# Optimization experiments

Hardware: AMD Instinct MI355X
Metric: run time of the kernel (lower is better)

## Reference

```python
"""Two layers of a hybrid diffusion / flow-matching trunk: a context-prefix pass and a denoising step that share all weights.

Layer 0 (even): multi-head latent attention (4 heads, low-rank compressed KV, decoupled 2-D axial rotary key) in parallel with a
  bidirectional RG-LRU (4 gate blocks). One combined input projection feeds both, and their outputs are concatenated into one output projection.
  This is followed by a PEER product-key expert channel mixer.
Layer 1 (odd): multi-scale centred pooling mixer (4 channel groups, windows 2/4/8/16), followed by a PEER channel mixer.
Every sub-layer uses pre-RMSNorm plus adaLN (shift, scale, gate) from SiLU(cond) through a per-layer linear map. A final RMSNorm is applied.
Context tokens use cond = c_ctx and read only context. Latent tokens use cond = c and read the cached context plus all latents.

Inputs:
  x_prompt       (BATCH, SEQ, D_MODEL)            context tokens of new requests
  x_sample       (DEC_BATCH, DEC_SEQ, D_MODEL)    noisy latent tokens, flattened grid of width GRID_W
  cache_ckv_l0   (DEC_BATCH, PAST_LEN, KV_LORA)   normalised compressed context KV of layer 0
  cache_krope_l0 (DEC_BATCH, PAST_LEN, QK_ROPE)   context decoupled rotary key of layer 0 (no position applied)
  state_lru_l0   (DEC_BATCH, 2, LRU_WIDTH)        final context RG-LRU states [forward, backward] of layer 0
  c              (DEC_BATCH, D_MODEL)             conditioning vectors of the denoising requests
  c_ctx          (D_MODEL,)                       learned context modulation vector
  followed by the weights.
Returns (y_prompt, y_sample, new_ckv_l0, new_krope_l0, new_lru_l0):
  y_prompt     (BATCH, SEQ, D_MODEL)
  y_sample     (DEC_BATCH, DEC_SEQ, D_MODEL)
  new_ckv_l0   (BATCH, SEQ, KV_LORA)
  new_krope_l0 (BATCH, SEQ, QK_ROPE)
  new_lru_l0   (BATCH, 2, LRU_WIDTH)
"""
import jax, jax.numpy as jnp
from jax import lax

D_MODEL = 1024
BATCH = 16
SEQ = 256
DEPTH = 2
DEC_BATCH = 8
DEC_SEQ = 2048
PAST_LEN = 256

GRID_W = 64
EPS = 1e-6
MLA_HEADS = 4
Q_LORA = 384
KV_LORA = 256
QK_NOPE = 128
QK_ROPE = 64
V_HEAD = 128
MLA_WIDTH = MLA_HEADS * V_HEAD
ROPE_BASE = 10000.0
Q_BLOCK = 128
LRU_WIDTH = 512
LRU_BLOCKS = 4
LRU_BLOCK = LRU_WIDTH // LRU_BLOCKS
CONV_W = 4
CONV_LEFT = 2
LRU_C = 8.0
IN_COLS = Q_LORA + KV_LORA + QK_ROPE + 2 * LRU_WIDTH
IN_SPLITS = (Q_LORA, Q_LORA + KV_LORA, Q_LORA + KV_LORA + QK_ROPE, Q_LORA + KV_LORA + QK_ROPE + LRU_WIDTH)
POOL_WINDOWS = (2, 4, 8, 16)
POOL_GROUP = D_MODEL // len(POOL_WINDOWS)
PEER_HEADS = 8
N_KEYS = 128
N_EXPERTS = N_KEYS * N_KEYS
PEER_DKEY = 256
PEER_TOPK = 16
PEER_CHUNK = 128


def rmsnorm(x, g):
    xf = x.astype(jnp.float32)
    y = xf * lax.rsqrt(jnp.mean(xf * xf, axis=-1, keepdims=True) + EPS)
    return (y * g.astype(jnp.float32)).astype(x.dtype)


def ada_params(cvec, w_mod, b_mod):
    m = jax.nn.silu(cvec) @ w_mod + b_mod
    return jnp.split(m[:, None, :], 6, axis=-1)


def axial_rope(n_tok):
    n_rows = n_tok // GRID_W
    rows = jnp.repeat(jnp.arange(n_rows, dtype=jnp.float32), GRID_W)
    cols = jnp.tile(jnp.arange(GRID_W, dtype=jnp.float32), n_rows)
    axis_dim = QK_ROPE // 2
    inv_freq = ROPE_BASE ** (-jnp.arange(0, axis_dim, 2, dtype=jnp.float32) / axis_dim)
    ang = jnp.concatenate([rows[:, None] * inv_freq, cols[:, None] * inv_freq], axis=-1)
    return jnp.cos(ang), jnp.sin(ang)


def apply_rope(x, cos, sin):
    xf = x.astype(jnp.float32)
    x1, x2 = xf[..., 0::2], xf[..., 1::2]
    rot = jnp.stack([x1 * cos - x2 * sin, x1 * sin + x2 * cos], axis=-1)
    return rot.reshape(x.shape).astype(x.dtype)


def mla_attention(q_nope, q_rope, k_nope, k_rope, v):
    B, Sq, H, _ = q_nope.shape
    nb = Sq // Q_BLOCK
    scale = (QK_NOPE + QK_ROPE) ** -0.5

    def to_blocks(t):
        return jnp.moveaxis(t.reshape(B, nb, Q_BLOCK, *t.shape[2:]), 1, 0)

    def one_block(qs):
        qn, qr = qs
        s = (jnp.einsum('bqhd,bkhd->bhqk', qn, k_nope).astype(jnp.float32)
             + jnp.einsum('bqhd,bkd->bhqk', qr, k_rope).astype(jnp.float32)) * scale
        p = jax.nn.softmax(s, axis=-1).astype(v.dtype)
        return jnp.einsum('bhqk,bkhd->bqhd', p, v)

    out = lax.map(one_block, (to_blocks(q_nope), to_blocks(q_rope)))
    return jnp.moveaxis(out, 0, 1).reshape(B, Sq, H * V_HEAD)


def depthwise_conv(x, w, b):
    S = x.shape[1]
    xp = jnp.pad(x, ((0, 0), (CONV_LEFT, CONV_W - 1 - CONV_LEFT), (0, 0)))
    y = xp[:, 0:S] * w[0]
    for k in range(1, CONV_W):
        y = y + xp[:, k:k + S] * w[k]
    return y + b


def rglru_coeffs(x, w_r, b_r, w_i, b_i, lam):
    B, S, _ = x.shape
    xf = x.astype(jnp.float32)
    xb = xf.reshape(B, S, LRU_BLOCKS, LRU_BLOCK)
    r = jax.nn.sigmoid(jnp.einsum('bsnc,ncd->bsnd', xb, w_r.astype(jnp.float32)).reshape(B, S, LRU_WIDTH) + b_r)
    i = jax.nn.sigmoid(jnp.einsum('bsnc,ncd->bsnd', xb, w_i.astype(jnp.float32)).reshape(B, S, LRU_WIDTH) + b_i)
    log_a = -LRU_C * r * jax.nn.softplus(-lam.astype(jnp.float32))
    a = jnp.exp(log_a)
    bx = jnp.sqrt(-jnp.expm1(2.0 * log_a)) * (i * xf)
    return a, bx


def linear_scan(a, bx, h0, reverse):
    def combine(l, r):
        a_l, b_l = l
        a_r, b_r = r
        return a_l * a_r, a_r * b_l + b_r
    A, Bc = lax.associative_scan(combine, (a, bx), axis=1, reverse=reverse)
    return A * h0[:, None, :] + Bc


def attn_lru_mixer(h, w_in, g_q, w_uq, g_kv, w_ukv, conv_w, conv_b, w_rg, b_rg, w_ig, b_ig, lam, w_o, ctx=None):
    B, S, _ = h.shape
    cq, ckv, krope, ux, ug = jnp.split(h @ w_in, IN_SPLITS, axis=-1)
    q = (rmsnorm(cq, g_q) @ w_uq).reshape(B, S, MLA_HEADS, QK_NOPE + QK_ROPE)
    q_nope, q_rope = q[..., :QK_NOPE], q[..., QK_NOPE:]
    ckv = rmsnorm(ckv, g_kv)
    if ctx is None:
        ckv_keys, krope_keys = ckv, krope
    else:
        ctx_ckv, ctx_krope, ctx_lru = ctx
        cos, sin = axial_rope(S)
        q_rope = apply_rope(q_rope, cos[:, None, :], sin[:, None, :])
        ckv_keys = jnp.concatenate([ctx_ckv.astype(ckv.dtype), ckv], axis=1)
        krope_keys = jnp.concatenate([ctx_krope.astype(krope.dtype), apply_rope(krope, cos, sin)], axis=1)
    Sk = ckv_keys.shape[1]
    kv = (ckv_keys @ w_ukv).reshape(B, Sk, MLA_HEADS, QK_NOPE + V_HEAD)
    attn = mla_attention(q_nope, q_rope, kv[..., :QK_NOPE], krope_keys, kv[..., QK_NOPE:])
    xc = depthwise_conv(ux, conv_w, conv_b)
    a_f, b_f = rglru_coeffs(xc, w_rg[0], b_rg[0], w_ig[0], b_ig[0], lam[0])
    a_b, b_b = rglru_coeffs(xc, w_rg[1], b_rg[1], w_ig[1], b_ig[1], lam[1])
    if ctx is None:
        h0_f = jnp.zeros((B, LRU_WIDTH), jnp.float32)
        h0_b = jnp.zeros((B, LRU_WIDTH), jnp.float32)
    else:
        h0_f = ctx_lru[:, 0].astype(jnp.float32)
        h0_b = ctx_lru[:, 1].astype(jnp.float32)
    h_f = linear_scan(a_f, b_f, h0_f, reverse=False)
    h_b = linear_scan(a_b, b_b, h0_b, reverse=True)
    rec = ((h_f + h_b) * jax.nn.gelu(ug.astype(jnp.float32))).astype(attn.dtype)
    out = jnp.concatenate([attn, rec], axis=-1) @ w_o
    if ctx is None:
        return out, (ckv, krope, jnp.stack([h_f[:, -1], h_b[:, 0]], axis=1))
    return out, None


def pool_mixer(h, w_pool, s_pool):
    B, S, _ = h.shape
    hf = h.astype(jnp.float32)
    cs = jnp.pad(jnp.cumsum(hf, axis=1), ((0, 0), (1, 0), (0, 0)))
    t = jnp.arange(S)
    outs = []
    for g, w in enumerate(POOL_WINDOWS):
        lo = jnp.clip(t - w // 2, 0, S)
        hi = jnp.clip(t + w - w // 2, 0, S)
        csg = cs[..., g * POOL_GROUP:(g + 1) * POOL_GROUP]
        mean = (csg[:, hi] - csg[:, lo]) / (hi - lo).astype(jnp.float32)[None, :, None]
        outs.append(mean - hf[..., g * POOL_GROUP:(g + 1) * POOL_GROUP])
    d = jnp.stack(outs, axis=2)
    y = jnp.einsum('bsgc,gcd->bsgd', d, w_pool.astype(jnp.float32)).reshape(B, S, D_MODEL)
    return (y * s_pool).astype(h.dtype)


def peer_ffn(h, w_q, sub_keys, u, v):
    B, S, D = h.shape
    xs = h.reshape((B * S) // PEER_CHUNK, PEER_CHUNK, D)
    half = PEER_DKEY // 2

    def chunk(xc):
        q = (xc @ w_q).reshape(PEER_CHUNK, PEER_HEADS, 2, half)
        s = jnp.einsum('thpc,hpnc->thpn', q, sub_keys).astype(jnp.float32)
        sv, si = lax.top_k(s, PEER_TOPK)
        cand = sv[..., 0, :, None] + sv[..., 1, None, :]
        cidx = si[..., 0, :, None] * N_KEYS + si[..., 1, None, :]
        fv, fi = lax.top_k(cand.reshape(PEER_CHUNK, PEER_HEADS, PEER_TOPK * PEER_TOPK), PEER_TOPK)
        eidx = jnp.take_along_axis(cidx.reshape(PEER_CHUNK, PEER_HEADS, PEER_TOPK * PEER_TOPK), fi, axis=-1)
        gates = jax.nn.softmax(fv, axis=-1)
        ue = jnp.take(u, eidx, axis=0)
        ve = jnp.take(v, eidx, axis=0)
        act = jax.nn.gelu(jnp.einsum('thkd,td->thk', ue, xc).astype(jnp.float32))
        return jnp.einsum('thk,thkd->td', (gates * act).astype(xc.dtype), ve)

    return lax.map(chunk, xs).reshape(B, S, D)


def setup_inputs(seed: int = 0) -> dict:
    key = jax.random.key(seed)
    ks = iter(jax.random.split(key, 64))

    def nrm(shape, s):
        return jax.random.normal(next(ks), shape, jnp.float32) * s

    def gain(n):
        return 1.0 + nrm((n,), 0.05)

    def lam_init():
        a_c = jax.random.uniform(next(ks), (2, LRU_WIDTH), jnp.float32, 0.9, 0.999)
        a = a_c ** (1.0 / LRU_C)
        return jnp.log(a) - jnp.log1p(-a)

    d_in = D_MODEL ** -0.5
    inp = {}
    inp['x_prompt'] = nrm((BATCH, SEQ, D_MODEL), 1.0)
    inp['x_sample'] = nrm((DEC_BATCH, DEC_SEQ, D_MODEL), 1.0)
    inp['cache_ckv_l0'] = nrm((DEC_BATCH, PAST_LEN, KV_LORA), 1.0)
    inp['cache_krope_l0'] = nrm((DEC_BATCH, PAST_LEN, QK_ROPE), 1.0)
    inp['state_lru_l0'] = nrm((DEC_BATCH, 2, LRU_WIDTH), 0.5)
    inp['c'] = nrm((DEC_BATCH, D_MODEL), 1.0)
    inp['c_ctx'] = nrm((D_MODEL,), 1.0)
    inp['w_mod_l0'] = nrm((D_MODEL, 6 * D_MODEL), 0.5 * d_in)
    inp['b_mod_l0'] = nrm((6 * D_MODEL,), 0.01)
    inp['w_mod_l1'] = nrm((D_MODEL, 6 * D_MODEL), 0.5 * d_in)
    inp['b_mod_l1'] = nrm((6 * D_MODEL,), 0.01)
    inp['g_mix_l0'] = gain(D_MODEL)
    inp['g_ffn_l0'] = gain(D_MODEL)
    inp['g_mix_l1'] = gain(D_MODEL)
    inp['g_ffn_l1'] = gain(D_MODEL)
    inp['w_in_l0'] = nrm((D_MODEL, IN_COLS), d_in)
    inp['g_q_l0'] = gain(Q_LORA)
    inp['w_uq_l0'] = nrm((Q_LORA, MLA_HEADS * (QK_NOPE + QK_ROPE)), Q_LORA ** -0.5)
    inp['g_kv_l0'] = gain(KV_LORA)
    inp['w_ukv_l0'] = nrm((KV_LORA, MLA_HEADS * (QK_NOPE + V_HEAD)), KV_LORA ** -0.5)
    inp['conv_w_l0'] = nrm((CONV_W, LRU_WIDTH), CONV_W ** -0.5)
    inp['conv_b_l0'] = nrm((LRU_WIDTH,), 0.01)
    inp['w_rg_l0'] = nrm((2, LRU_BLOCKS, LRU_BLOCK, LRU_BLOCK), LRU_BLOCK ** -0.5)
    inp['b_rg_l0'] = nrm((2, LRU_WIDTH), 0.01)
    inp['w_ig_l0'] = nrm((2, LRU_BLOCKS, LRU_BLOCK, LRU_BLOCK), LRU_BLOCK ** -0.5)
    inp['b_ig_l0'] = nrm((2, LRU_WIDTH), 0.01)
    inp['lam_l0'] = lam_init()
    inp['w_o_l0'] = nrm((MLA_WIDTH + LRU_WIDTH, D_MODEL), (MLA_WIDTH + LRU_WIDTH) ** -0.5)
    inp['w_pool_l1'] = nrm((len(POOL_WINDOWS), POOL_GROUP, POOL_GROUP), POOL_GROUP ** -0.5)
    inp['s_pool_l1'] = 1.0 + nrm((D_MODEL,), 0.1)
    for l in range(DEPTH):
        inp['peer_wq_l%d' % l] = nrm((D_MODEL, PEER_HEADS * PEER_DKEY), d_in)
        inp['peer_keys_l%d' % l] = nrm((PEER_HEADS, 2, N_KEYS, PEER_DKEY // 2), (PEER_DKEY // 2) ** -0.5)
        inp['peer_u_l%d' % l] = nrm((N_EXPERTS, D_MODEL), d_in)
        inp['peer_v_l%d' % l] = nrm((N_EXPERTS, D_MODEL), PEER_HEADS ** -0.5)
    inp['g_final'] = gain(D_MODEL)
    return inp


def reference(x_prompt, x_sample, cache_ckv_l0, cache_krope_l0, state_lru_l0, c, c_ctx,
              w_mod_l0, b_mod_l0, w_mod_l1, b_mod_l1,
              g_mix_l0, g_ffn_l0, g_mix_l1, g_ffn_l1,
              w_in_l0, g_q_l0, w_uq_l0, g_kv_l0, w_ukv_l0, conv_w_l0, conv_b_l0,
              w_rg_l0, b_rg_l0, w_ig_l0, b_ig_l0, lam_l0, w_o_l0,
              w_pool_l1, s_pool_l1,
              peer_wq_l0, peer_keys_l0, peer_u_l0, peer_v_l0,
              peer_wq_l1, peer_keys_l1, peer_u_l1, peer_v_l1,
              g_final):
    w_mod = (w_mod_l0, w_mod_l1)
    b_mod = (b_mod_l0, b_mod_l1)
    g_mix = (g_mix_l0, g_mix_l1)
    g_ffn = (g_ffn_l0, g_ffn_l1)
    even_mixers = ((w_in_l0, g_q_l0, w_uq_l0, g_kv_l0, w_ukv_l0, conv_w_l0, conv_b_l0,
                    w_rg_l0, b_rg_l0, w_ig_l0, b_ig_l0, lam_l0, w_o_l0),)
    odd_mixers = ((w_pool_l1, s_pool_l1),)
    peers = ((peer_wq_l0, peer_keys_l0, peer_u_l0, peer_v_l0),
             (peer_wq_l1, peer_keys_l1, peer_u_l1, peer_v_l1))

    def trunk(x, cvec, ctx_caches):
        new_state = []
        for layer in range(DEPTH):
            sh_m, sc_m, gt_m, sh_f, sc_f, gt_f = ada_params(cvec, w_mod[layer], b_mod[layer])
            h = rmsnorm(x, g_mix[layer]) * (1.0 + sc_m) + sh_m
            if layer % 2 == 0:
                ctx = None if ctx_caches is None else ctx_caches[layer // 2]
                mix, st = attn_lru_mixer(h, *even_mixers[layer // 2], ctx=ctx)
                if ctx is None:
                    new_state.append(st)
            else:
                mix = pool_mixer(h, *odd_mixers[layer // 2])
            x = x + gt_m * mix
            h = rmsnorm(x, g_ffn[layer]) * (1.0 + sc_f) + sh_f
            x = x + gt_f * peer_ffn(h, *peers[layer])
        return rmsnorm(x, g_final), new_state

    y_prompt, prompt_state = trunk(x_prompt, c_ctx[None, :], None)
    y_sample, _ = trunk(x_sample, c, ((cache_ckv_l0, cache_krope_l0, state_lru_l0),))
    new_ckv_l0, new_krope_l0, new_lru_l0 = prompt_state[0]
    return (y_prompt, y_sample, new_ckv_l0, new_krope_l0, new_lru_l0)
```

## Files before the change

### kernel.hip

```cpp
#include <hip/hip_runtime.h>
#include <hip/hip_cooperative_groups.h>
#include <cstdio>
#include <cstdint>
namespace cg = cooperative_groups;


typedef unsigned short bf16_t;
typedef unsigned char u8_t;
typedef float f32x16 __attribute__((ext_vector_type(16)));
typedef float f32x2 __attribute__((ext_vector_type(2)));
typedef unsigned u32x4 __attribute__((ext_vector_type(4)));
typedef float f32x4v __attribute__((ext_vector_type(4)));

#define T_TOK 20480
#define T_CTX 4096
#define R_KEYS 22528
#define NSTAGE 19
#define NTHR 512
#define NWV 8
#define LAS __attribute__((address_space(3)))

#define XB_TMO      128
#define XB_XCNT(j)  (256  + 64 * (j))
#define XB_XSUB(j)  (1280 + 64 * (j))
#define XB_XGEN(j)  (2304 + 64 * (j))
#define XB_TOP      3328
#define XB_TOPGEN   3392
#define XCD_BAR_WORDS 3456
#define XB_SPIN_CAP (1u << 22)
__device__ __forceinline__ unsigned xb_ld(unsigned* p)              { return __hip_atomic_load(p, __ATOMIC_RELAXED, __HIP_MEMORY_SCOPE_AGENT); }
__device__ __forceinline__ unsigned xb_add(unsigned* p, unsigned v) { return __hip_atomic_fetch_add(p, v, __ATOMIC_RELAXED, __HIP_MEMORY_SCOPE_AGENT); }
__device__ __forceinline__ unsigned xb_xcc_id() { return (unsigned)__builtin_amdgcn_s_getreg((3 << 11) | 20) & 0xFu; }
#define XB_SPIN(cond, bar) do { unsigned _sp = 0; while (cond) { __builtin_amdgcn_s_sleep(1); \
    if ((++_sp & 255u) == 0u) { if (xb_ld(&(bar)[XB_TMO])) break; if (_sp > XB_SPIN_CAP) { atomicAdd(&(bar)[XB_TMO], 1u); break; } } } } while (0)
struct XcdBarrier { unsigned* bar; unsigned x; volatile LAS unsigned* st; };
__device__ __forceinline__ XcdBarrier xcd_barrier_post(unsigned* bar, volatile LAS unsigned* st) {
    XcdBarrier b; b.bar = bar; b.x = xb_xcc_id(); b.st = st;
    if (threadIdx.x == 0) (void)xb_add(&bar[XB_XCNT(b.x)], 1u);
    return b;
}
__device__ __forceinline__ void xcd_barrier_complete(unsigned* bar, unsigned x, unsigned& nloc, unsigned& nx) {
    const unsigned G = gridDim.x * gridDim.y * gridDim.z;
    unsigned sum, cnt, mine, sp = 0u;
    for (;;) {
        sum = 0u; cnt = 0u; mine = 0u;
#pragma unroll
        for (unsigned j = 0; j < 16; ++j) { const unsigned c = xb_ld(&bar[XB_XCNT(j)]); sum += c; cnt += (c > 0u) ? 1u : 0u; mine = (j == x) ? c : mine; }
        if (sum == G) break;
        __builtin_amdgcn_s_sleep(1);
        if ((++sp & 255u) == 0u) { if (xb_ld(&bar[XB_TMO])) break; if (sp > XB_SPIN_CAP) { atomicAdd(&bar[XB_TMO], 1u); break; } }
    }
    nloc = mine > 0u ? mine : 1u; nx = cnt > 0u ? cnt : 1u;
}
__device__ __forceinline__ int tidx();
__device__ __forceinline__ void xcd_barrier(const XcdBarrier& b) {
    asm volatile("s_waitcnt vmcnt(0)" ::: "memory");
    __syncthreads();
    if (tidx() == 0) {
        unsigned* bar = b.bar;
        __builtin_amdgcn_s_waitcnt(0);
        unsigned nloc = b.st[0], nx = b.st[1];
        if (nloc == 0u) { xcd_barrier_complete(bar, b.x, nloc, nx); b.st[0] = nloc; b.st[1] = nx; }
        const unsigned old = xb_add(&bar[XB_XSUB(b.x)], 1u);
        const unsigned gen = old / nloc;
        if (old + 1u == (gen + 1u) * nloc) {
            __builtin_amdgcn_fence(__ATOMIC_RELEASE, "agent");
            asm volatile("s_waitcnt vmcnt(0)" ::: "memory");
            const unsigned og = xb_add(&bar[XB_TOP], 1u);
            const unsigned tg = og / nx;
            if (og + 1u == (tg + 1u) * nx) xb_add(&bar[XB_TOPGEN], 1u);
            else XB_SPIN(xb_ld(&bar[XB_TOPGEN]) == tg, bar);
            __builtin_amdgcn_fence(__ATOMIC_ACQUIRE, "agent");
            xb_add(&bar[XB_XGEN(b.x)], 1u);
            asm volatile("s_waitcnt vmcnt(0)" ::: "memory");
        } else {
            XB_SPIN(xb_ld(&bar[XB_XGEN(b.x)]) == gen, bar);
            __builtin_amdgcn_fence(__ATOMIC_ACQUIRE, "agent");
            asm volatile("s_waitcnt vmcnt(0)" ::: "memory");
        }
    }
    __syncthreads();
}

struct Params {
    const float *x_prompt, *x_sample, *cache_ckv, *cache_krope, *state_lru, *c, *c_ctx;
    const float *w_mod[2], *b_mod[2], *g_mix[2], *g_ffn[2];
    const float *w_in, *g_q, *w_uq, *g_kv, *w_ukv, *conv_w, *conv_b, *w_rg, *b_rg, *w_ig, *b_ig, *lam, *w_o, *w_pool, *s_pool;
    const float *peer_wq[2], *peer_keys[2], *peer_u[2], *peer_v[2];
    const float* g_final;
    float* out;
    unsigned* bar; float* mod; float* ropetab;
    bf16_t *wt_in, *wt_uq, *wt_ukv, *wt_gate, *wt_o, *wt_pool, *wt_pq[2], *keysb[2];
    u8_t *u8[2], *v8[2]; float *su[2], *sv[2];
    bf16_t *hbuf, *P, *cqn, *ckvk, *kropek, *xc, *ug, *q, *Kn, *vT, *bxb, *qp, *h3;
    float *a, *agg, *gates; int* eidx; bf16_t* xres;
    bf16_t* mix; float *zbuf, *wbuf; unsigned *hqh, *hql; float* hsc; float* spl; bf16_t* a1m;
};

extern __shared__ __attribute__((aligned(16))) unsigned char smem[];
#define WTAB_OFF (131072 + 64)
__device__ __forceinline__ int hw_wave_slot() { return (int)(__builtin_amdgcn_s_getreg(0x2804) & 63u); }
__device__ __forceinline__ void wtab_init() { if ((threadIdx.x & 63) == 0) ((volatile int*)(smem + WTAB_OFF))[hw_wave_slot()] = (int)(threadIdx.x >> 6); }
__device__ __forceinline__ int tidx() {
    const int w = __builtin_amdgcn_readfirstlane(((volatile int*)(smem + WTAB_OFF))[hw_wave_slot()]);
    return (w << 6) | (int)__builtin_amdgcn_mbcnt_hi(~0u, __builtin_amdgcn_mbcnt_lo(~0u, 0u));
}
__device__ __forceinline__ float bf2f(bf16_t v) { return __uint_as_float(((unsigned)v) << 16); }
typedef __bf16 bf16x2_t __attribute__((ext_vector_type(2)));
__device__ __forceinline__ bf16_t f2bf(float f) { return __builtin_bit_cast(unsigned short, (__bf16)f); }
__device__ __forceinline__ unsigned pack_bf16(float a, float b) { bf16x2_t v = {(__bf16)a, (__bf16)b}; return __builtin_bit_cast(unsigned, v); }
typedef unsigned u32x2 __attribute__((ext_vector_type(2)));
typedef int i32x4 __attribute__((ext_vector_type(4)));
#define DPP_F(v, ctrl) __int_as_float(__builtin_amdgcn_update_dpp(0, __float_as_int(v), ctrl, 0xf, 0xf, true))
__device__ __forceinline__ float wave_sum(float v) {
    v += DPP_F(v, 0xB1); v += DPP_F(v, 0x4E); v += DPP_F(v, 0x141); v += DPP_F(v, 0x128);
    u32x2 r = __builtin_amdgcn_permlane16_swap(__float_as_uint(v), __float_as_uint(v), false, false);
    v = __uint_as_float(r[0]) + __uint_as_float(r[1]);
    r = __builtin_amdgcn_permlane32_swap(__float_as_uint(v), __float_as_uint(v), false, false);
    return __uint_as_float(r[0]) + __uint_as_float(r[1]);
}
__device__ __forceinline__ float wave_max(float v) {
    v = fmaxf(v, DPP_F(v, 0xB1)); v = fmaxf(v, DPP_F(v, 0x4E)); v = fmaxf(v, DPP_F(v, 0x141)); v = fmaxf(v, DPP_F(v, 0x128));
    u32x2 r = __builtin_amdgcn_permlane16_swap(__float_as_uint(v), __float_as_uint(v), false, false);
    v = fmaxf(__uint_as_float(r[0]), __uint_as_float(r[1]));
    r = __builtin_amdgcn_permlane32_swap(__float_as_uint(v), __float_as_uint(v), false, false);
    return fmaxf(__uint_as_float(r[0]), __uint_as_float(r[1]));
}
__device__ __forceinline__ float gelu_tanh(float x) {
    const float u = 0.7978845608028654f * (x + 0.044715f * x * x * x);
    const float e = __expf(2.f * u);
    const float th = 1.f - 2.f / (e + 1.f);
    return 0.5f * x * (1.f + th);
}
__device__ __forceinline__ float sigmoidf_(float x) { return 1.f / (1.f + __expf(-x)); }
__device__ __forceinline__ float silu_(float x) { return x / (1.f + __expf(-x)); }

struct TokInfo { int smp, b, s, S, mi, keyrow; };
__device__ __forceinline__ TokInfo tokinfo(int T) {
    TokInfo t;
    if (T < T_CTX) { t.smp = 0; t.b = T >> 8; t.s = T & 255; t.S = 256; t.mi = 0; t.keyrow = T; }
    else { const int u = T - T_CTX; t.smp = 1; t.b = u >> 11; t.s = u & 2047; t.S = 2048; t.mi = 1 + t.b; t.keyrow = T_CTX + t.b * 2304 + 256 + t.s; }
    return t;
}
__device__ __forceinline__ const float* x_in_row(const Params& p, int T) { return T < T_CTX ? p.x_prompt + (size_t)T * 1024 : p.x_sample + (size_t)(T - T_CTX) * 1024; }
__device__ __forceinline__ const float* modv(const Params& p, int l, int mi, int j) { return p.mod + ((size_t)(l * 9 + mi) * 6 + j) * 1024; }

__device__ __forceinline__ void unpack8(const uint4 r, float (&f)[8]) {
    f[0] = __uint_as_float(r.x << 16); f[1] = __uint_as_float(r.x & 0xffff0000u);
    f[2] = __uint_as_float(r.y << 16); f[3] = __uint_as_float(r.y & 0xffff0000u);
    f[4] = __uint_as_float(r.z << 16); f[5] = __uint_as_float(r.z & 0xffff0000u);
    f[6] = __uint_as_float(r.w << 16); f[7] = __uint_as_float(r.w & 0xffff0000u);
}

namespace pg8 {
typedef short bf16x8 __attribute__((ext_vector_type(8)));
typedef float f32x4 __attribute__((ext_vector_type(4)));
constexpr int BM = 256, BK = 64, HALF = 128, HTB = HALF * BK * 2  , STAGE_BYTES = 8 * HTB;
__device__ __forceinline__ int lds_byte(int r, int c) { const int st = (r >> 4) * 2 + (c >> 5), rr = r & 15, cc = c & 31, ob = rr * 64 + cc * 2; return st * 1024 + (ob ^ (((ob >> 9) & 1) << 5)); }
__device__ __forceinline__ void stage_rc(int b, int& R, int& C) { const int st = b / 1024, sb = b % 1024, swz = sb ^ (((sb >> 9) & 1) << 5); R = (st >> 1) * 16 + swz / 64; C = (st & 1) * 32 + (swz % 64) / 2; }
__device__ __forceinline__ int perm32(int rho) { const int n = rho >> 4, i = rho & 15; return 8 * (i >> 2) + 4 * n + (i & 3); }
struct Unit { int pm, pn; const char* A; const char* B; };
template <class Epi, class Sched, bool ALIGN_EPI, bool SP2>
__device__ __forceinline__ void gemm_phase(LAS unsigned char* lds, const int lda, const int ldb, const int K, const Sched& S, const Epi& E) {
    __builtin_amdgcn_sched_barrier(0);
    const int tid = tidx(), wid = __builtin_amdgcn_readfirstlane(tid >> 6), lane = tid & 63, wr = wid >> 2, wc = wid & 3, fr = lane & 15, fq = lane >> 4;
    const int nt = K / BK;
    unsigned voffA[2], voffB[2];
#pragma unroll
    for (int i = 0; i < 2; ++i) { int R, C; stage_rc(tid * 16 + i * 8192, R, C); const int Rb = Epi::PERM ? ((R & ~31) + perm32(R & 31)) : R;
        voffA[i] = (unsigned)(R * lda + C) * 2u; voffB[i] = (unsigned)(Rb * ldb + C) * 2u; }
    const size_t kstep = (size_t)(BK * 2);
    const size_t hstepA = (size_t)HALF * lda * 2, hstepB = (size_t)HALF * ldb * 2;
    const unsigned ldsw = (unsigned)wid * 1024u;
    const int aoff = lds_byte(wr * 64 + fr, fq * 8), boff = lds_byte(wc * 32 + fr, fq * 8);
#define PG8_SA(b, h) (((b) * 2 + (h)) * HTB)
#define PG8_SB(b, h) ((4 + (b) * 2 + (h)) * HTB)
#define PG8_STAGE(bufoff, gbase, voff) do { _Pragma("unroll") for (int _i = 0; _i < 2; ++_i) \
        __builtin_amdgcn_global_load_lds((const unsigned*)((const char*)(gbase) + (voff)[_i]), (LAS unsigned*)(lds + (bufoff) + ldsw + _i * 8192), 16, 0, 0); } while (0)
#define PG8_LDA(dst, b, h) do { _Pragma("unroll") for (int m = 0; m < 4; ++m) _Pragma("unroll") for (int k = 0; k < 2; ++k) dst[m][k] = *(const LAS bf16x8*)(lds + PG8_SA(b, h) + aoff + m * 2048 + k * 1024); } while (0)
#define PG8_LDB(dst, b, h) do { _Pragma("unroll") for (int n = 0; n < 2; ++n) _Pragma("unroll") for (int k = 0; k < 2; ++k) dst[n][k] = *(const LAS bf16x8*)(lds + PG8_SB(b, h) + boff + n * 2048 + k * 1024); } while (0)
#define PG8_MMA(ai, bj, At, Bt) do { __builtin_amdgcn_s_setprio(1); _Pragma("unroll") for (int m = 0; m < 4; ++m) _Pragma("unroll") for (int n = 0; n < 2; ++n) _Pragma("unroll") for (int k = 0; k < 2; ++k) \
        acc[ai][bj][m][n] = __builtin_amdgcn_mfma_f32_16x16x32_bf16(Bt[n][k], At[m][k], acc[ai][bj][m][n], 0, 0, 0); __builtin_amdgcn_s_setprio(0); } while (0)
#define PG8_WAIT_V(n) asm volatile("s_waitcnt vmcnt(" #n ")" ::: "memory")
#define PG8_WAIT_L(n) asm volatile("s_waitcnt lgkmcnt(" #n ")" ::: "memory")
#define PG8_BAR __builtin_amdgcn_s_barrier()
#define PG8_SCHED __builtin_amdgcn_sched_barrier(0)
    Unit cur, nxt; int ui = 0;
    if (!S.next(0, cur)) return;
    f32x4 acc[2][2][4][2];
#pragma unroll
    for (int a = 0; a < 2; ++a)
#pragma unroll
        for (int b = 0; b < 2; ++b)
#pragma unroll
            for (int m = 0; m < 4; ++m)
#pragma unroll
                for (int n = 0; n < 2; ++n) acc[a][b][m][n] = (f32x4){0.f, 0.f, 0.f, 0.f};
    bf16x8 At[4][2], B0[2][2], B1[2][2];
    const char* cA = cur.A; const char* cB = cur.B;
    if constexpr (SP2) {
        PG8_STAGE(PG8_SB(0, 0), cB, voffB); PG8_STAGE(PG8_SB(0, 1), cB + hstepB, voffB); PG8_STAGE(PG8_SA(0, 0), cA, voffA); PG8_STAGE(PG8_SA(0, 1), cA + hstepA, voffA);
        if (wr == 1) PG8_BAR;
        PG8_WAIT_V(2); PG8_BAR;
        PG8_STAGE(PG8_SB(1, 0), cB + kstep, voffB); PG8_STAGE(PG8_SA(1, 0), cA + kstep, voffA); PG8_STAGE(PG8_SB(1, 1), cB + hstepB + kstep, voffB);
        PG8_WAIT_V(6); PG8_BAR;
    } else {
        PG8_STAGE(PG8_SB(0, 0), cB, voffB); PG8_STAGE(PG8_SA(0, 0), cA, voffA); PG8_STAGE(PG8_SB(0, 1), cB + hstepB, voffB); PG8_STAGE(PG8_SA(0, 1), cA + hstepA, voffA);
        if (wr == 1) PG8_BAR;
        PG8_WAIT_V(4); PG8_BAR;
        PG8_STAGE(PG8_SB(1, 0), cB + kstep, voffB); PG8_STAGE(PG8_SA(1, 0), cA + kstep, voffA); PG8_STAGE(PG8_SB(1, 1), cB + hstepB + kstep, voffB);
        PG8_WAIT_V(6); PG8_BAR;
    }
    for (;;) {
        const bool has_next = S.next(ui + 1, nxt);
        const char* nA = has_next ? nxt.A : cA; const char* nB = has_next ? nxt.B : cB;
#pragma unroll 1
        for (int t = 0; t < nt; t += 2) {
            const bool last = (t == nt - 2);
            const char* a1 = cA + (size_t)(t + 1) * kstep;
            const char* a2 = last ? nA : cA + (size_t)(t + 2) * kstep; const char* b2 = last ? nB : cB + (size_t)(t + 2) * kstep;
            const char* a3 = a2 + kstep; const char* b3 = b2 + kstep;
            if constexpr (SP2) {
            PG8_LDB(B0, 0, 0); PG8_LDB(B1, 0, 1); PG8_SCHED; PG8_LDA(At, 0, 0); PG8_STAGE(PG8_SA(1, 1), a1 + hstepA, voffA);
            PG8_WAIT_V(8); PG8_WAIT_L(0); PG8_BAR; PG8_MMA(0, 0, At, B0); PG8_MMA(0, 1, At, B1); PG8_BAR; PG8_SCHED;
            PG8_LDA(At, 0, 1); PG8_STAGE(PG8_SB(0, 0), b2, voffB); PG8_STAGE(PG8_SB(0, 1), b2 + hstepB, voffB); PG8_STAGE(PG8_SA(0, 0), a2, voffA);
            PG8_WAIT_V(8); PG8_WAIT_L(0); PG8_BAR; PG8_MMA(1, 0, At, B0); PG8_MMA(1, 1, At, B1); PG8_BAR; PG8_SCHED;
            PG8_LDB(B0, 1, 0); PG8_LDB(B1, 1, 1); PG8_SCHED; PG8_LDA(At, 1, 0); PG8_STAGE(PG8_SA(0, 1), a2 + hstepA, voffA);
            PG8_WAIT_V(8); PG8_WAIT_L(0); PG8_BAR; PG8_MMA(0, 0, At, B0); PG8_MMA(0, 1, At, B1); PG8_BAR; PG8_SCHED;
            PG8_LDA(At, 1, 1); PG8_STAGE(PG8_SB(1, 0), b3, voffB); PG8_STAGE(PG8_SB(1, 1), b3 + hstepB, voffB); PG8_STAGE(PG8_SA(1, 0), a3, voffA);
            PG8_WAIT_V(8); PG8_WAIT_L(0); PG8_BAR; PG8_MMA(1, 0, At, B0); PG8_MMA(1, 1, At, B1); PG8_BAR; PG8_SCHED;
            } else {
            PG8_LDB(B0, 0, 0); PG8_SCHED; PG8_LDA(At, 0, 0); PG8_STAGE(PG8_SA(1, 1), a1 + hstepA, voffA);
            PG8_WAIT_L(8); PG8_BAR; PG8_WAIT_L(0); PG8_MMA(0, 0, At, B0); PG8_BAR; PG8_SCHED;
            PG8_LDB(B1, 0, 1); PG8_STAGE(PG8_SB(0, 0), b2, voffB);
            PG8_BAR; PG8_WAIT_L(0); PG8_MMA(0, 1, At, B1); PG8_BAR;
            PG8_LDA(At, 0, 1); PG8_STAGE(PG8_SA(0, 0), a2, voffA);
            PG8_BAR; PG8_WAIT_L(0); PG8_MMA(1, 0, At, B0); PG8_BAR; PG8_SCHED;
            PG8_STAGE(PG8_SB(0, 1), b2 + hstepB, voffB);
            PG8_WAIT_V(6); PG8_BAR; PG8_MMA(1, 1, At, B1); PG8_BAR;
            PG8_LDB(B0, 1, 0); PG8_SCHED; PG8_LDA(At, 1, 0); PG8_STAGE(PG8_SA(0, 1), a2 + hstepA, voffA);
            PG8_WAIT_L(8); PG8_BAR; PG8_WAIT_L(0); PG8_MMA(0, 0, At, B0); PG8_BAR; PG8_SCHED;
            PG8_LDB(B1, 1, 1); PG8_STAGE(PG8_SB(1, 0), b3, voffB);
            PG8_BAR; PG8_WAIT_L(0); PG8_MMA(0, 1, At, B1); PG8_BAR;
            PG8_LDA(At, 1, 1); PG8_STAGE(PG8_SA(1, 0), a3, voffA);
            PG8_BAR; PG8_WAIT_L(0); PG8_MMA(1, 0, At, B0); PG8_BAR; PG8_SCHED;
            PG8_STAGE(PG8_SB(1, 1), b3 + hstepB, voffB);
            PG8_WAIT_V(6); PG8_BAR; PG8_MMA(1, 1, At, B1); PG8_BAR;
            }
        }
        if constexpr (ALIGN_EPI) { if (wr == 0) PG8_BAR; }
        E(acc, cur, wr, wc, fr, fq);
        if (!has_next) break;
#pragma unroll
        for (int a = 0; a < 2; ++a)
#pragma unroll
            for (int b = 0; b < 2; ++b)
#pragma unroll
                for (int m = 0; m < 4; ++m)
#pragma unroll
                    for (int n = 0; n < 2; ++n) acc[a][b][m][n] = (f32x4){0.f, 0.f, 0.f, 0.f};
        cur = nxt; cA = nA; cB = nB; ++ui;
        if constexpr (ALIGN_EPI) { if (wr == 1) PG8_BAR; }
    }
    PG8_WAIT_V(0);
    if constexpr (!ALIGN_EPI) { if (wr == 0) PG8_BAR; }
    PG8_BAR;
    __builtin_amdgcn_sched_barrier(0);
#undef PG8_SA
#undef PG8_SB
#undef PG8_STAGE
#undef PG8_LDA
#undef PG8_LDB
#undef PG8_MMA
#undef PG8_WAIT_V
#undef PG8_WAIT_L
#undef PG8_BAR
#undef PG8_SCHED
}
struct TileOrder {
    int nN, total; const char* A; const char* B; size_t tA, tB;
    __device__ __forceinline__ bool next(int i, Unit& u) const {
        const int item = blockIdx.x + i * gridDim.x; if (item >= total) return false;
        const int lt = item >> 3; u.pn = lt % nN; u.pm = (lt / nN) * 8 + (item & 7);
        u.A = A + (size_t)u.pm * tA; u.B = B + (size_t)u.pn * tB; return true;
    }
};
}

typedef __bf16 bf16x8_t __attribute__((ext_vector_type(8)));
__device__ __forceinline__ int lds_off(int row, int chunk) { return row * 128 + ((chunk ^ ((row >> 1) & 7)) << 4); }
template <int TM, int TN, int WM, int WN>
__device__ __forceinline__ void gemm_acc(const bf16_t* __restrict__ As, int lda, const bf16_t* __restrict__ Bs, int ldb, int K, f32x16 (&acc)[TM][TN]) {
    static_assert(TM * WM == 4 && TN * WN == 4 && WM * WN == 4, "tile is 128 x 128, 4 waves");
    const int tid = tidx() & 255, lane = tid & 63, wid = tid >> 6, wm = wid / WN, wn = wid % WN, hl = lane >> 5, cl = lane & 31;
    unsigned char* sm = smem + (tidx() >> 8) * 65536;
#pragma unroll
    for (int i = 0; i < TM; ++i)
#pragma unroll
        for (int j = 0; j < TN; ++j)
#pragma unroll
            for (int r = 0; r < 16; ++r) acc[i][j][r] = 0.f;
    const int srow0 = wid * 32 + (lane >> 3), pc = lane & 7;
    const bf16_t* ga[4]; const bf16_t* gb[4];
#pragma unroll
    for (int i = 0; i < 4; ++i) {
        const int row = srow0 + 8 * i, lc = pc ^ ((row >> 1) & 7);
        ga[i] = As + (size_t)row * lda + lc * 8; gb[i] = Bs + (size_t)row * ldb + lc * 8;
    }
    unsigned char* lbase = sm + wid * 4096 + lane * 16;
    __syncthreads();
#pragma unroll
    for (int i = 0; i < 4; ++i) {
        __builtin_amdgcn_global_load_lds((const unsigned*)ga[i], (unsigned*)(lbase + i * 1024), 16, 0, 0);
        __builtin_amdgcn_global_load_lds((const unsigned*)gb[i], (unsigned*)(lbase + 16384 + i * 1024), 16, 0, 0);
    }
    asm volatile("s_waitcnt vmcnt(0)" ::: "memory");
    __syncthreads();
    const int nk = K >> 6;
    for (int kt = 0; kt < nk; ++kt) {
        const int cur = (kt & 1) * 32768, nxt = 32768 - cur;
        if (kt + 1 < nk) {
#pragma unroll
            for (int i = 0; i < 4; ++i) {
                __builtin_amdgcn_global_load_lds((const unsigned*)(ga[i] + (kt + 1) * 64), (unsigned*)(lbase + nxt + i * 1024), 16, 0, 0);
                __builtin_amdgcn_global_load_lds((const unsigned*)(gb[i] + (kt + 1) * 64), (unsigned*)(lbase + nxt + 16384 + i * 1024), 16, 0, 0);
            }
        }
#pragma unroll
        for (int ks = 0; ks < 4; ++ks) {
            bf16x8_t af[TM], bfr[TN];
#pragma unroll
            for (int i = 0; i < TM; ++i) af[i] = __builtin_bit_cast(bf16x8_t, *(const u32x4*)(sm + cur + lds_off(32 * (TM * wm + i) + cl, 2 * ks + hl)));
#pragma unroll
            for (int j = 0; j < TN; ++j) bfr[j] = __builtin_bit_cast(bf16x8_t, *(const u32x4*)(sm + cur + 16384 + lds_off(32 * (TN * wn + j) + cl, 2 * ks + hl)));
#pragma unroll
            for (int i = 0; i < TM; ++i)
#pragma unroll
                for (int j = 0; j < TN; ++j) acc[i][j] = __builtin_amdgcn_mfma_f32_32x32x16_bf16(af[i], bfr[j], acc[i][j], 0, 0, 0);
        }
        asm volatile("s_waitcnt vmcnt(0)" ::: "memory");
        __syncthreads();
    }
}
#define ACC_ROW(TMv, wm, i, r, hl) (32 * ((TMv) * (wm) + (i)) + ((r) & 3) + 8 * ((r) >> 2) + 4 * (hl))
#define ACC_COL(TNv, wn, j, cl)    (32 * ((TNv) * (wn) + (j)) + (cl))

#define N_ADA 384
#define NW_IN   (1792 * 1024)
#define NW_UQ   (768 * 384)
#define NW_UKV  (1024 * 256)
#define NW_GATE (4 * 512 * 128)
#define NW_O    (1024 * 1024)
#define NW_POOL (4 * 256 * 256)
#define NW_PQ   (2048 * 1024)
#define NW_KEYS (16 * 128 * 128)
#define NW_CKV  (8 * 256 * 256)
#define NW_CKR  (8 * 256 * 64)
#define NW_ROPE 3072
#define NW_SP 1024
#define NT_IN 448
#define NT_UQ 72
#define NT_UKV 64
#define NT_O 256
#define NT_POOL 64
#define NT_PQ 512
#define N_TR (NT_IN + NT_UQ + NT_UKV + NT_O + NT_POOL + 2 * NT_PQ)
#define NE_TOTAL (NW_GATE + 2 * NW_KEYS + NW_CKV + NW_CKR + NW_ROPE + NW_SP)
#define N_CONV_ITEMS ((NE_TOTAL + 4095) / 4096)
#define N_FP8_ITEMS (65536 / NWV / 4)

__device__ __forceinline__ void conv_elem(const Params& p, int e) {
    if (e < NW_GATE) {
        const int c = e & 127, cg = (e >> 7) & 511, nb = e >> 16;
        const int dir = cg >> 8, dg = (cg >> 6) & 3, ri = (cg >> 5) & 1, d = dg * 32 + (cg & 31);
        const float* src = ri ? p.w_ig : p.w_rg;
        p.wt_gate[e] = f2bf(src[(((size_t)dir * 4 + nb) * 128 + c) * 128 + d]); return; } e -= NW_GATE;
#pragma unroll
    for (int l = 0; l < 2; ++l) { if (e < NW_KEYS) { p.keysb[l][e] = f2bf(p.peer_keys[l][e]); return; } e -= NW_KEYS; }
    if (e < NW_CKV) { const int col = e & 255, j = (e >> 8) & 255, b = e >> 16; p.ckvk[(size_t)(T_CTX + b * 2304 + j) * 256 + col] = f2bf(p.cache_ckv[e]); return; } e -= NW_CKV;
    if (e < NW_CKR) { const int col = e & 63, j = (e >> 6) & 255, b = e >> 14; p.kropek[(size_t)(T_CTX + b * 2304 + j) * 64 + col] = f2bf(p.cache_krope[e]); return; } e -= NW_CKR;
    if (e < NW_ROPE) {
        int idx = e, isrow = e < 1024; if (!isrow) idx -= 1024;
        const int half = isrow ? 512 : 1024; const int sn = idx >= half; if (sn) idx -= half;
        const int pos = idx >> 4, fi = idx & 15;
        const float invf = exp2f(-(float)fi * (13.287712379549449f / 16.f));
        const float ang = (float)pos * invf;
        p.ropetab[e] = sn ? sinf(ang) : cosf(ang); return; } e -= NW_ROPE;
    if (e < NW_SP) { const float nl = -p.lam[e]; p.spl[e] = fmaxf(nl, 0.f) + log1pf(__expf(-fabsf(nl))); return; }
}
__device__ __forceinline__ void tr_tile(const float* __restrict__ src, int ldsrc, int nvalid, bf16_t* __restrict__ dst, int lddst, int k0, int n0, float scl = 1.f) {
    float* tile = (float*)(smem + (tidx() >> 8) * 32768);
    const int tid = tidx() & 255;
    __syncthreads();
#pragma unroll
    for (int i = 0; i < 4; ++i) {
        const int k = (tid >> 4) + 16 * i, n = (tid & 15) * 4;
        float4 v = make_float4(0.f, 0.f, 0.f, 0.f);
        if (n0 + n < nvalid) v = *(const float4*)(src + (size_t)(k0 + k) * ldsrc + n0 + n);
        tile[k * 65 + n] = v.x; tile[k * 65 + n + 1] = v.y; tile[k * 65 + n + 2] = v.z; tile[k * 65 + n + 3] = v.w;
    }
    __syncthreads();
    const int n = tid >> 2, kq = (tid & 3) * 16;
    unsigned w[8];
#pragma unroll
    for (int j = 0; j < 8; ++j) w[j] = pack_bf16(tile[(kq + 2 * j) * 65 + n] * scl, tile[(kq + 2 * j + 1) * 65 + n] * scl);
    uint4* d = (uint4*)(dst + (size_t)(n0 + n) * lddst + k0 + kq);
    d[0] = make_uint4(w[0], w[1], w[2], w[3]); d[1] = make_uint4(w[4], w[5], w[6], w[7]);
}
__device__ __forceinline__ void tr_item(const Params& p, int t) {
    if (t < NT_IN) { tr_tile(p.w_in, 1728, 1728, p.wt_in, 1024, (t % 16) * 64, (t / 16) * 64); return; } t -= NT_IN;
    if (t < NT_UQ) { tr_tile(p.w_uq, 768, 768, p.wt_uq, 384, (t % 6) * 64, (t / 6) * 64, 0.07216878364870322f * 1.4426950408889634f  ); return; } t -= NT_UQ;
    if (t < NT_UKV) {
        const int n0 = (t / 4) * 64, h = n0 >> 8, kv = (n0 >> 7) & 1, nn = kv * 512 + h * 128 + (n0 & 127);
        tr_tile(p.w_ukv, 1024, 1024, p.wt_ukv + ((ptrdiff_t)nn - n0) * 256, 256, (t % 4) * 64, n0); return; } t -= NT_UKV;
    if (t < NT_O) { tr_tile(p.w_o, 1024, 1024, p.wt_o, 1024, (t % 16) * 64, (t / 16) * 64); return; } t -= NT_O;
    if (t < NT_POOL) { const int g = t >> 4, tt = t & 15; tr_tile(p.w_pool + (size_t)g * 65536, 256, 256, p.wt_pool + (size_t)g * 65536, 256, (tt & 3) * 64, (tt >> 2) * 64); return; } t -= NT_POOL;
    if (t < NT_PQ) { tr_tile(p.peer_wq[0], 2048, 2048, p.wt_pq[0], 1024, (t % 16) * 64, (t / 16) * 64); return; } t -= NT_PQ;
    tr_tile(p.peer_wq[1], 2048, 2048, p.wt_pq[1], 1024, (t % 16) * 64, (t / 16) * 64);
}

__device__ void st_prologue(const Params& p) {
    const int tid = tidx(), lane = tid & 63, wid = tid >> 6;
    const int n_items = N_ADA + N_TR / 2 + N_CONV_ITEMS + N_FP8_ITEMS;
    for (int item = blockIdx.x; item < n_items; item += gridDim.x) {
        if (item < N_ADA) {
            float* svec = (float*)smem;
            float* red = (float*)(smem + 9 * 4096);
            __syncthreads();
            for (int i = tid; i < 9 * 1024; i += NTHR) { const int bc = i >> 10, k = i & 1023; const float cv = bc == 0 ? p.c_ctx[k] : p.c[(size_t)(bc - 1) * 1024 + k]; svec[i] = silu_(cv); }
            __syncthreads();
            const int cidx = item * 32 + (lane & 7) * 4, l = cidx / 6144, col = cidx % 6144, k0 = (wid * 8 + (lane >> 3)) * 16;
            const float* w = p.w_mod[l] + (size_t)k0 * 6144 + col;
            float acc[9][4];
#pragma unroll
            for (int b = 0; b < 9; ++b) { acc[b][0] = 0.f; acc[b][1] = 0.f; acc[b][2] = 0.f; acc[b][3] = 0.f; }
#pragma unroll 8
            for (int k = 0; k < 16; ++k) {
                const float4 wv = *(const float4*)(w + (size_t)k * 6144);
#pragma unroll
                for (int b = 0; b < 9; ++b) { const float sv = svec[b * 1024 + k0 + k]; acc[b][0] += wv.x * sv; acc[b][1] += wv.y * sv; acc[b][2] += wv.z * sv; acc[b][3] += wv.w * sv; }
            }
#pragma unroll
            for (int b = 0; b < 9; ++b)
#pragma unroll
                for (int j = 0; j < 4; ++j) { float v = acc[b][j]; v += __shfl_xor(v, 8); v += __shfl_xor(v, 16); v += __shfl_xor(v, 32); acc[b][j] = v; }
            if (lane < 8) {
#pragma unroll
                for (int b = 0; b < 9; ++b)
#pragma unroll
                    for (int j = 0; j < 4; ++j) red[(wid * 9 + b) * 32 + lane * 4 + j] = acc[b][j];
            }
            __syncthreads();
            for (int i = tid; i < 9 * 32; i += NTHR) {
                const int b = i >> 5, c = i & 31;
                const int ci = item * 32 + c, ll = ci / 6144, cc = ci % 6144;
                float v = 0.f;
#pragma unroll
                for (int w8 = 0; w8 < 8; ++w8) v += red[(w8 * 9 + b) * 32 + c];
                p.mod[(size_t)(ll * 9 + b) * 6144 + cc] = v + p.b_mod[ll][cc];
            }
        } else if (item < N_ADA + N_TR / 2) {
            tr_item(p, (item - N_ADA) * 2 + (tid >> 8));
        } else if (item < N_ADA + N_TR / 2 + N_CONV_ITEMS) {
            const int base = (item - N_ADA - N_TR / 2) * 4096;
            for (int i = tid; i < 4096; i += NTHR) { const int e = base + i; if (e < NE_TOTAL) conv_elem(p, e); }
        } else {
            const int row0 = ((item - N_ADA - N_TR / 2 - N_CONV_ITEMS) * NWV + wid) * 4;
            const int tb = row0 >> 14, er0 = row0 & 16383, l = tb >> 1;
            const float* src = ((tb & 1) ? p.peer_v[l] : p.peer_u[l]) + (size_t)er0 * 1024 + lane * 16;
            u8_t* dst = ((tb & 1) ? p.v8[l] : p.u8[l]) + (size_t)er0 * 512 + lane * 8;
            float* sc = ((tb & 1) ? p.sv[l] : p.su[l]) + er0;
            f32x4v f[4][4];
#pragma unroll
            for (int r = 0; r < 4; ++r)
#pragma unroll
                for (int j = 0; j < 4; ++j) f[r][j] = __builtin_nontemporal_load((const f32x4v*)(src + (size_t)r * 1024 + 4 * j));
#pragma unroll
            for (int r = 0; r < 4; ++r) {
                float am = 0.f, sq = 0.f;
#pragma unroll
                for (int j = 0; j < 4; ++j) {
                    am = fmaxf(fmaxf(am, fmaxf(fabsf(f[r][j][0]), fabsf(f[r][j][1]))), fmaxf(fabsf(f[r][j][2]), fabsf(f[r][j][3])));
                    sq += (f[r][j][0] * f[r][j][0] + f[r][j][1] * f[r][j][1]) + (f[r][j][2] * f[r][j][2] + f[r][j][3] * f[r][j][3]);
                }
                unsigned w[2]; float scale;
                if (tb & 1) {
                    sq = wave_sum(sq);
                    const float rms = sqrtf(sq * (1.f / 1024.f));
                    scale = rms > 0.f ? 0.3352f * rms : 1.f; const float inv = 1.f / scale;
#pragma unroll
                    for (int j = 0; j < 2; ++j) {
                        unsigned pk = 0u;
#pragma unroll
                        for (int i = 0; i < 8; ++i) {
                            const float x = f[r][2 * j + (i >> 2)][i & 3] * inv;
                            const int q = (int)fminf(fmaxf(rintf(x), -8.f), 7.f) + 8;
                            pk |= (unsigned)q << (8 * (i & 3) + 4 * (i >> 2));
                        }
                        w[j] = pk;
                    }
                } else {
                    sq = wave_sum(sq);
                    const float rms = sqrtf(sq * (1.f / 1024.f));
                    scale = rms > 0.f ? 0.3352f * rms : 1.f; const float inv = 1.f / scale;
#pragma unroll
                    for (int j = 0; j < 2; ++j) {
                        unsigned pk = 0u;
#pragma unroll
                        for (int i = 0; i < 8; ++i) {
                            const float x = f[r][2 * j + (i >> 2)][i & 3] * inv;
                            const int q = (int)fminf(fmaxf(rintf(x), -8.f), 7.f);
                            pk |= ((unsigned)q & 15u) << (4 * i);
                        }
                        w[j] = pk;
                    }
                }
                *(uint2*)(dst + (size_t)r * 512) = make_uint2(w[0], w[1]);
                if (lane == 0) sc[r] = scale;
            }
        }
    }
}

template <int FIRST>
__device__ void st_resnorm(const Params& p, int l) {
    const int lane = tidx() & 63, wid = tidx() >> 6, stride = gridDim.x * NWV;
    for (int T0 = blockIdx.x * NWV + wid; T0 < T_TOK; T0 += 2 * stride) {
        float4 xa[2][4]; uint4 xb[2][2]; uint4 ma[2][2];
#pragma unroll
        for (int u = 0; u < 2; ++u) {
            const int T = min(T0 + u * stride, T_TOK - 1);
            const uint4* mp = (const uint4*)(p.mix + (size_t)T * 1024 + lane * 16);
            if (FIRST) { const float* x0 = x_in_row(p, T) + lane * 16;
#pragma unroll
                for (int j = 0; j < 4; ++j) xa[u][j] = *(const float4*)(x0 + 4 * j); }
            else { const uint4* xp = (const uint4*)(p.xres + (size_t)T * 1024 + lane * 16); xb[u][0] = xp[0]; xb[u][1] = xp[1]; }
            ma[u][0] = mp[0]; ma[u][1] = mp[1];
        }
#pragma unroll
        for (int u = 0; u < 2; ++u) {
            const int T = T0 + u * stride;
            if (T < T_TOK) {
                const TokInfo ti = tokinfo(T);
                bf16_t* xr = p.xres + (size_t)T * 1024 + lane * 16;
                const float* gt = modv(p, l, ti.mi, 2) + lane * 16;
                float x0v[16];
                if (FIRST) {
#pragma unroll
                    for (int j = 0; j < 4; ++j) { x0v[4 * j] = xa[u][j].x; x0v[4 * j + 1] = xa[u][j].y; x0v[4 * j + 2] = xa[u][j].z; x0v[4 * j + 3] = xa[u][j].w; }
                } else { float t8[8]; unpack8(xb[u][0], t8);
#pragma unroll
                    for (int j = 0; j < 8; ++j) x0v[j] = t8[j];
                    unpack8(xb[u][1], t8);
#pragma unroll
                    for (int j = 0; j < 8; ++j) x0v[8 + j] = t8[j]; }
                float m[16]; { float t8[8]; unpack8(ma[u][0], t8);
#pragma unroll
                    for (int j = 0; j < 8; ++j) m[j] = t8[j];
                    unpack8(ma[u][1], t8);
#pragma unroll
                    for (int j = 0; j < 8; ++j) m[8 + j] = t8[j]; }
                if (!FIRST) {
                    const int W = 2 << (lane >> 4), wlo = max(ti.s - (W >> 1), 0), whi = min(ti.s + (W >> 1), ti.S);
                    const bf16_t* base = p.mix + (size_t)(T - ti.s) * 1024 + lane * 16;
                    float pa[16];
#pragma unroll
                    for (int j = 0; j < 16; ++j) pa[j] = 0.f;
#pragma unroll 1
                    for (int kc = 0; kc < 16; kc += 4) {
                        uint4 ra[4][2];
#pragma unroll
                        for (int k = 0; k < 4; ++k) {
                            const int t2 = ti.s - (W >> 1) + kc + k;
                            const bool ok = (kc + k < W) && t2 >= wlo && t2 < whi;
                            const uint4* rp = (const uint4*)(base + (size_t)(ok ? t2 : ti.s) * 1024);
                            ra[k][0] = ok ? rp[0] : make_uint4(0u, 0u, 0u, 0u); ra[k][1] = ok ? rp[1] : make_uint4(0u, 0u, 0u, 0u);
                        }
#pragma unroll
                        for (int k = 0; k < 4; ++k) { float t8[8]; unpack8(ra[k][0], t8);
#pragma unroll
                            for (int j = 0; j < 8; ++j) pa[j] += t8[j];
                            unpack8(ra[k][1], t8);
#pragma unroll
                            for (int j = 0; j < 8; ++j) pa[8 + j] += t8[j]; }
                    }
                    const float winv = 1.f / (float)(whi - wlo);
#pragma unroll
                    for (int j = 0; j < 16; ++j) m[j] = pa[j] * winv - m[j];
                }
                float v[16]; float ss = 0.f;
#pragma unroll
                for (int j = 0; j < 4; ++j) {
                    float4 g = *(const float4*)(gt + 4 * j);
                    if (!FIRST) { const float4 sp = *(const float4*)(p.s_pool + lane * 16 + 4 * j); g.x *= sp.x; g.y *= sp.y; g.z *= sp.z; g.w *= sp.w; }
                    v[4 * j] = x0v[4 * j] + g.x * m[4 * j]; v[4 * j + 1] = x0v[4 * j + 1] + g.y * m[4 * j + 1]; v[4 * j + 2] = x0v[4 * j + 2] + g.z * m[4 * j + 2]; v[4 * j + 3] = x0v[4 * j + 3] + g.w * m[4 * j + 3];
                }
                { uint4* xw = (uint4*)xr;
                  xw[0] = make_uint4(pack_bf16(v[0], v[1]), pack_bf16(v[2], v[3]), pack_bf16(v[4], v[5]), pack_bf16(v[6], v[7]));
                  xw[1] = make_uint4(pack_bf16(v[8], v[9]), pack_bf16(v[10], v[11]), pack_bf16(v[12], v[13]), pack_bf16(v[14], v[15])); }
#pragma unroll
                for (int j = 0; j < 16; ++j) ss += v[j] * v[j];
                ss = wave_sum(ss);
                const float rstd = rsqrtf(ss * (1.f / 1024.f) + 1e-6f);
                const float* sh = modv(p, l, ti.mi, 3) + lane * 16; const float* sc = modv(p, l, ti.mi, 4) + lane * 16; const float* gg = p.g_ffn[l] + lane * 16;
                float hval[16]; float hm = 0.f;
#pragma unroll
                for (int j = 0; j < 16; ++j) { hval[j] = v[j] * rstd * gg[j] * (1.f + sc[j]) + sh[j]; hm = fmaxf(hm, fabsf(hval[j])); }
                unsigned w[8];
#pragma unroll
                for (int j = 0; j < 8; ++j) w[j] = pack_bf16(hval[2 * j], hval[2 * j + 1]);
                uint4* d = (uint4*)(p.hbuf + (size_t)T * 1024 + lane * 16);
                d[0] = make_uint4(w[0], w[1], w[2], w[3]); d[1] = make_uint4(w[4], w[5], w[6], w[7]);
                hm = wave_max(hm);
                const float hs = hm > 0.f ? hm * (1.f / 119.f) : 1.f, hinv = 1.f / hs;
                unsigned ph[2] = {0u, 0u}, pl[2] = {0u, 0u};
#pragma unroll
                for (int j = 0; j < 16; ++j) {
                    const int h8 = (int)rintf(hval[j] * hinv);
                    const int lo = ((h8 + 8) & 15) - 8, hi = (h8 - lo) >> 4;
                    ph[j >> 3] |= ((unsigned)hi & 15u) << (4 * (j & 7)); pl[j >> 3] |= ((unsigned)lo & 15u) << (4 * (j & 7));
                }
                *(uint2*)(p.hqh + (size_t)T * 128 + lane * 2) = make_uint2(ph[0], ph[1]);
                *(uint2*)(p.hql + (size_t)T * 128 + lane * 2) = make_uint2(pl[0], pl[1]);
                if (lane == 0) p.hsc[T] = hs;
            }
        }
    }
}

template <int SRC>
__device__ void st_norm(const Params& p, int l, int which, const float* g, bf16_t* dst) {
    const int lane = tidx() & 63, wid = tidx() >> 6, stride = gridDim.x * NWV;
    for (int T0 = blockIdx.x * NWV + wid; T0 < T_TOK; T0 += 2 * stride) {
        float v[2][16];
#pragma unroll
        for (int u = 0; u < 2; ++u) {
            const int T = min(T0 + u * stride, T_TOK - 1);
            const float* src = x_in_row(p, T) + lane * 16;
#pragma unroll
            for (int j = 0; j < 4; ++j) { const float4 f = *(const float4*)(src + 4 * j); v[u][4 * j] = f.x; v[u][4 * j + 1] = f.y; v[u][4 * j + 2] = f.z; v[u][4 * j + 3] = f.w; }
        }
#pragma unroll
        for (int u = 0; u < 2; ++u) {
            const int T = T0 + u * stride;
            if (T < T_TOK) {
                const TokInfo ti = tokinfo(T);
                float ss = 0.f;
#pragma unroll
                for (int j = 0; j < 16; ++j) ss += v[u][j] * v[u][j];
                ss = wave_sum(ss);
                const float rstd = rsqrtf(ss * (1.f / 1024.f) + 1e-6f);
                const float* sh = modv(p, l, ti.mi, which ? 3 : 0) + lane * 16; const float* sc = modv(p, l, ti.mi, which ? 4 : 1) + lane * 16; const float* gg = g + lane * 16;
                unsigned w[8];
#pragma unroll
                for (int j = 0; j < 8; ++j) w[j] = pack_bf16(v[u][2 * j] * rstd * gg[2 * j] * (1.f + sc[2 * j]) + sh[2 * j], v[u][2 * j + 1] * rstd * gg[2 * j + 1] * (1.f + sc[2 * j + 1]) + sh[2 * j + 1]);
                uint4* d = (uint4*)(dst + (size_t)T * 1024 + lane * 16);
                d[0] = make_uint4(w[0], w[1], w[2], w[3]); d[1] = make_uint4(w[4], w[5], w[6], w[7]);
            }
        }
    }
}

struct EpiStoreBf16 {
    static constexpr bool PERM = true;
    bf16_t* O; int ldc;
    __device__ __forceinline__ void operator()(const pg8::f32x4 (&acc)[2][2][4][2], const pg8::Unit& u, int wr, int wc, int fr, int fq) const {
#pragma unroll
        for (int ai = 0; ai < 2; ++ai)
#pragma unroll
            for (int m = 0; m < 4; ++m) {
                bf16_t* rowp = O + (size_t)(u.pm * 256 + ai * 128 + wr * 64 + m * 16 + fr) * ldc + u.pn * 256 + wc * 32 + 8 * fq;
#pragma unroll
                for (int bj = 0; bj < 2; ++bj) {
                    const pg8::f32x4 v0 = acc[ai][bj][m][0], v1 = acc[ai][bj][m][1];
                    *(uint4*)(rowp + bj * 128) = make_uint4(pack_bf16(v0[0], v0[1]), pack_bf16(v0[2], v0[3]), pack_bf16(v1[0], v1[1]), pack_bf16(v1[2], v1[3]));
                }
            }
    }
};
__device__ void st_gemm1(const Params& p) {
    pg8::TileOrder S; S.nN = 7; S.total = 80 * 7; S.A = (const char*)p.hbuf; S.B = (const char*)p.wt_in; S.tA = (size_t)256 * 1024 * 2; S.tB = (size_t)256 * 1024 * 2;
    EpiStoreBf16 E; E.O = p.P; E.ldc = 1792;
    pg8::gemm_phase<EpiStoreBf16, pg8::TileOrder, true, true>((LAS unsigned char*)smem, 1024, 1024, 1024, S, E);
}

__device__ void st_postproj(const Params& p) {
    const int lane = tidx() & 63, wid = tidx() >> 6;
    float* o_ckv = p.out + 20971520, *o_kr = p.out + 22020096;
    for (int T = blockIdx.x * NWV + wid; T < T_TOK; T += gridDim.x * NWV) {
        const TokInfo ti = tokinfo(T);
        const bf16_t* Pr = p.P + (size_t)T * 1792;
        float cq[8], ck[8];
#pragma unroll
        for (int j = 0; j < 8; ++j) { cq[j] = 0.f; ck[j] = 0.f; }
        if (lane < 48) unpack8(*(const uint4*)(Pr + lane * 8), cq);
        if (lane < 32) unpack8(*(const uint4*)(Pr + 384 + lane * 8), ck);
        float s1 = 0.f, s2 = 0.f;
#pragma unroll
        for (int j = 0; j < 8; ++j) { s1 += cq[j] * cq[j]; s2 += ck[j] * ck[j]; }
        s1 = wave_sum(s1); s2 = wave_sum(s2);
        const float r1 = rsqrtf(s1 * (1.f / 384.f) + 1e-6f), r2 = rsqrtf(s2 * (1.f / 256.f) + 1e-6f);
        if (lane < 48) {
            const float4 ga = *(const float4*)(p.g_q + lane * 8), gb = *(const float4*)(p.g_q + lane * 8 + 4);
            uint4 o; o.x = pack_bf16(cq[0] * r1 * ga.x, cq[1] * r1 * ga.y); o.y = pack_bf16(cq[2] * r1 * ga.z, cq[3] * r1 * ga.w);
            o.z = pack_bf16(cq[4] * r1 * gb.x, cq[5] * r1 * gb.y); o.w = pack_bf16(cq[6] * r1 * gb.z, cq[7] * r1 * gb.w);
            *(uint4*)(p.cqn + (size_t)T * 384 + lane * 8) = o;
        }
        if (lane < 32) {
            const float4 ga = *(const float4*)(p.g_kv + lane * 8), gb = *(const float4*)(p.g_kv + lane * 8 + 4);
            float y[8] = {ck[0] * r2 * ga.x, ck[1] * r2 * ga.y, ck[2] * r2 * ga.z, ck[3] * r2 * ga.w, ck[4] * r2 * gb.x, ck[5] * r2 * gb.y, ck[6] * r2 * gb.z, ck[7] * r2 * gb.w};
            uint4 o; o.x = pack_bf16(y[0], y[1]); o.y = pack_bf16(y[2], y[3]); o.z = pack_bf16(y[4], y[5]); o.w = pack_bf16(y[6], y[7]);
            *(uint4*)(p.ckvk + (size_t)ti.keyrow * 256 + lane * 8) = o;
            if (!ti.smp) { float4* d = (float4*)(o_ckv + (size_t)T * 256 + lane * 8); d[0] = make_float4(y[0], y[1], y[2], y[3]); d[1] = make_float4(y[4], y[5], y[6], y[7]); }
        }
        if (lane < 8) {
            float v[8]; unpack8(*(const uint4*)(Pr + 640 + lane * 8), v);
            float y[8];
            if (ti.smp) {
                const int gr = ti.s >> 6, gc = ti.s & 63;
#pragma unroll
                for (int i = 0; i < 4; ++i) {
                    const int pr = lane * 4 + i;
                    const float cs = pr < 16 ? p.ropetab[gr * 16 + pr] : p.ropetab[1024 + gc * 16 + (pr - 16)];
                    const float sn = pr < 16 ? p.ropetab[512 + gr * 16 + pr] : p.ropetab[2048 + gc * 16 + (pr - 16)];
                    y[2 * i] = v[2 * i] * cs - v[2 * i + 1] * sn; y[2 * i + 1] = v[2 * i] * sn + v[2 * i + 1] * cs;
                }
            } else {
#pragma unroll
                for (int i = 0; i < 8; ++i) y[i] = v[i];
                float4* d = (float4*)(o_kr + (size_t)T * 64 + lane * 8); d[0] = make_float4(v[0], v[1], v[2], v[3]); d[1] = make_float4(v[4], v[5], v[6], v[7]);
            }
            uint4 o; o.x = pack_bf16(y[0], y[1]); o.y = pack_bf16(y[2], y[3]); o.z = pack_bf16(y[4], y[5]); o.w = pack_bf16(y[6], y[7]);
            *(uint4*)(p.kropek + (size_t)ti.keyrow * 64 + lane * 8) = o;
        }
        {
            const int ch = lane * 8;
            float y[8];
            { const float4 a = *(const float4*)(p.conv_b + ch), b = *(const float4*)(p.conv_b + ch + 4); y[0] = a.x; y[1] = a.y; y[2] = a.z; y[3] = a.w; y[4] = b.x; y[5] = b.y; y[6] = b.z; y[7] = b.w; }
#pragma unroll
            for (int k = 0; k < 4; ++k) {
                const int s2i = ti.s + k - 2;
                if (s2i >= 0 && s2i < ti.S) {
                    float u[8]; unpack8(*(const uint4*)(p.P + (size_t)(T + k - 2) * 1792 + 704 + ch), u);
                    const float4 a = *(const float4*)(p.conv_w + k * 512 + ch), b = *(const float4*)(p.conv_w + k * 512 + ch + 4);
                    y[0] += a.x * u[0]; y[1] += a.y * u[1]; y[2] += a.z * u[2]; y[3] += a.w * u[3]; y[4] += b.x * u[4]; y[5] += b.y * u[5]; y[6] += b.z * u[6]; y[7] += b.w * u[7];
                }
            }
            uint4 o; o.x = pack_bf16(y[0], y[1]); o.y = pack_bf16(y[2], y[3]); o.z = pack_bf16(y[4], y[5]); o.w = pack_bf16(y[6], y[7]);
            *(uint4*)(p.xc + (size_t)T * 512 + ch) = o;
            *(uint4*)(p.ug + (size_t)T * 512 + ch) = *(const uint4*)(Pr + 1216 + ch);
        }
    }
}

struct EpiVT {
    static constexpr bool PERM = true;
    bf16_t* vT;
    __device__ __forceinline__ void operator()(const pg8::f32x4 (&acc)[2][2][4][2], const pg8::Unit& u, int wr, int wc, int fr, int fq) const {
        const int R0 = u.pn * 256;
        size_t sbase; int Sk, pos0;
        if (R0 < T_CTX) { Sk = 256; pos0 = 0; sbase = (size_t)(R0 >> 8) * 4 * 128 * 256; }
        else { const int uu = R0 - T_CTX; const int sq = uu / 2304; Sk = 2304; pos0 = uu - sq * 2304; sbase = (size_t)T_CTX * 512 + (size_t)sq * 4 * 128 * 2304; }
        bf16_t* vb = vT + sbase + pos0 + wc * 32 + 8 * fq;
#pragma unroll
        for (int ai = 0; ai < 2; ++ai)
#pragma unroll
            for (int m = 0; m < 4; ++m) {
                const int r = u.pm * 256 + ai * 128 + wr * 64 + m * 16 + fr;
                bf16_t* rowp = vb + (size_t)r * Sk;
#pragma unroll
                for (int bj = 0; bj < 2; ++bj) {
                    const pg8::f32x4 v0 = acc[ai][bj][m][0], v1 = acc[ai][bj][m][1];
                    *(uint4*)(rowp + bj * 128) = make_uint4(pack_bf16(v0[0], v0[1]), pack_bf16(v0[2], v0[3]), pack_bf16(v1[0], v1[1]), pack_bf16(v1[2], v1[3]));
                }
            }
    }
};
#define N_G4 (160 * 16)
__device__ void st_gemm234(const Params& p) {
    {
        pg8::TileOrder S; S.nN = 3; S.total = 80 * 3; S.A = (const char*)p.cqn; S.B = (const char*)p.wt_uq; S.tA = (size_t)256 * 384 * 2; S.tB = (size_t)256 * 384 * 2;
        EpiStoreBf16 E; E.O = p.q; E.ldc = 768;
        pg8::gemm_phase<EpiStoreBf16, pg8::TileOrder, true, true>((LAS unsigned char*)smem, 384, 384, 384, S, E);
    }
    {
        pg8::TileOrder S; S.nN = 2; S.total = 88 * 2; S.A = (const char*)p.ckvk; S.B = (const char*)p.wt_ukv; S.tA = (size_t)256 * 256 * 2; S.tB = (size_t)256 * 256 * 2;
        EpiStoreBf16 E; E.O = p.Kn; E.ldc = 512;
        pg8::gemm_phase<EpiStoreBf16, pg8::TileOrder, true, true>((LAS unsigned char*)smem, 256, 256, 256, S, E);
    }
    {
        struct OrderVT {
            const char* W; const char* Kr;
            __device__ __forceinline__ bool next(int i, pg8::Unit& u) const {
                const int item = blockIdx.x + i * gridDim.x; if (item >= 88 * 2) return false;
                const int lt = item >> 3; u.pm = lt & 1; u.pn = (lt >> 1) * 8 + (item & 7);
                u.A = W + (size_t)u.pm * 256 * 256 * 2; u.B = Kr + (size_t)u.pn * 256 * 256 * 2; return true;
            }
        } S; S.W = (const char*)(p.wt_ukv + (size_t)512 * 256); S.Kr = (const char*)p.ckvk;
        EpiVT E; E.vT = p.vT;
        pg8::gemm_phase<EpiVT, OrderVT, true, true>((LAS unsigned char*)smem, 256, 256, 256, S, E);
    }
}

__device__ void st_gates(const Params& p) {
    const int half = tidx() >> 8, lane = tidx() & 63, wid = (tidx() >> 6) & 3, wm = wid >> 1, wn = wid & 1, hl = lane >> 5, cl = lane & 31;
    for (int item = blockIdx.x; item < N_G4 / 2; item += gridDim.x) {
        f32x16 acc[2][2];
        const int lt = (item >> 3) * 2 + half, tj = lt & 3, nb = (lt >> 2) & 3, tm = (lt >> 4) * 8 + (item & 7);
        gemm_acc<2, 2, 2, 2>(p.wt_gate + ((size_t)nb * 512 + tj * 128) * 128, 128, p.xc + (size_t)tm * 128 * 512 + nb * 128, 512, 128, acc);
        const int dir = tj >> 1, dg = (tj & 1) * 2 + wm;
#pragma unroll
        for (int gq = 0; gq < 4; ++gq) {
            const int ch0 = nb * 128 + dg * 32 + 8 * gq + 4 * hl;
            const float4 brg = *(const float4*)(p.b_rg + dir * 512 + ch0), big = *(const float4*)(p.b_ig + dir * 512 + ch0), sp = *(const float4*)(p.spl + dir * 512 + ch0);
            const float br[4] = {brg.x, brg.y, brg.z, brg.w}, bi[4] = {big.x, big.y, big.z, big.w}, spv[4] = {sp.x, sp.y, sp.z, sp.w};
#pragma unroll
            for (int j = 0; j < 2; ++j) {
                const int T = tm * 128 + 64 * wn + 32 * j + cl;
                const uint2 xr = *(const uint2*)(p.xc + (size_t)T * 512 + ch0);
                const float xv[4] = {__uint_as_float(xr.x << 16), __uint_as_float(xr.x & 0xffff0000u), __uint_as_float(xr.y << 16), __uint_as_float(xr.y & 0xffff0000u)};
                float am[4], bx[4];
#pragma unroll
                for (int e = 0; e < 4; ++e) {
                    const float rg = __builtin_amdgcn_rcpf(1.f + __expf(-(acc[0][j][4 * gq + e] + br[e]))), ig = __builtin_amdgcn_rcpf(1.f + __expf(-(acc[1][j][4 * gq + e] + bi[e])));
                    const float la = -8.f * rg * spv[e];
                    const float av = __expf(la);
                    am[e] = 1.f - av;
                    bx[e] = __builtin_amdgcn_sqrtf(fmaxf(1.f - av * av, 0.f)) * ig * xv[e];
                }
                *(uint2*)(p.a1m + ((size_t)T * 2 + dir) * 512 + ch0) = make_uint2(pack_bf16(am[0], am[1]), pack_bf16(am[2], am[3]));
                *(uint2*)(p.bxb + ((size_t)T * 2 + dir) * 512 + ch0) = make_uint2(pack_bf16(bx[0], bx[1]), pack_bf16(bx[2], bx[3]));
            }
        }
    }
}

#define N_ATT (64 + 256)
#define SCH 64
#define NCHK (T_TOK / SCH)
#define N_S1 (NCHK * 2)
__device__ void scan_s1_item(const Params& p, int it) {
    const int chunk = it >> 1, dc = (it & 1) * 512 + tidx(), dir = dc >> 9, ch = dc & 511;
    const int T0 = chunk * SCH;
    float A = 1.f, B = 0.f;
#pragma unroll 8
    for (int i = 0; i < SCH; ++i) {
        const int T = dir ? (T0 + SCH - 1 - i) : (T0 + i);
        const float av = 1.f - bf2f(p.a1m[((size_t)T * 2 + dir) * 512 + ch]), bv = bf2f(p.bxb[((size_t)T * 2 + dir) * 512 + ch]);
        A *= av; B = B * av + bv;
    }
    *(float2*)(p.agg + (((size_t)chunk * 2 + dir) * 512 + ch) * 2) = make_float2(A, B);
}

__device__ __forceinline__ int perm23(int r) { return (r & 0x13) | ((r & 4) << 1) | ((r & 8) >> 1); }
__device__ void attn_item_mfma(const Params& p, int it) {
    int seq, h, qb, Sk, T0, R0; size_t vbase;
    if (it < 64) { seq = it >> 2; h = it & 3; qb = 0; Sk = 256; T0 = seq * 256; R0 = seq * 256; vbase = (size_t)(seq * 4 + h) * 128 * 256; }
    else { const int u = it - 64; seq = u >> 5; h = (u >> 3) & 3; qb = u & 7; Sk = 2304; T0 = T_CTX + seq * 2048 + qb * 256; R0 = T_CTX + seq * 2304; vbase = (size_t)T_CTX * 512 + (size_t)(seq * 4 + h) * 128 * 2304; }
    const int tid = tidx(), lane = tid & 63, wid = tid >> 6, hl = lane >> 5, cl = lane & 31;
    bf16x8_t qf[12];
    {
        const bf16_t* qrow = p.q + (size_t)(T0 + 32 * wid + cl) * 768 + h * 192 + 8 * hl;
#pragma unroll
        for (int ks = 0; ks < 12; ++ks) qf[ks] = __builtin_bit_cast(bf16x8_t, *(const u32x4*)(qrow + 16 * ks));
        if (it >= 64) {
            const int sp = qb * 256 + 32 * wid + cl, gr = sp >> 6, gc = sp & 63;
#pragma unroll
            for (int ks = 8; ks < 12; ++ks) {
                const u32x4 w = __builtin_bit_cast(u32x4, qf[ks]); u32x4 o;
#pragma unroll
                for (int i = 0; i < 4; ++i) {
                    const int pr = 8 * (ks - 8) + 4 * hl + i;
                    const float cs = ks < 10 ? p.ropetab[gr * 16 + pr] : p.ropetab[1024 + gc * 16 + (pr - 16)];
                    const float sn = ks < 10 ? p.ropetab[512 + gr * 16 + pr] : p.ropetab[2048 + gc * 16 + (pr - 16)];
                    const float x0 = __uint_as_float(w[i] << 16), x1 = __uint_as_float(w[i] & 0xffff0000u);
                    o[i] = pack_bf16(x0 * cs - x1 * sn, x0 * sn + x1 * cs);
                }
                qf[ks] = __builtin_bit_cast(bf16x8_t, o);
            }
        }
    }
    f32x16 oacc[4];
#pragma unroll
    for (int d = 0; d < 4; ++d)
#pragma unroll
        for (int r = 0; r < 16; ++r) oacc[d][r] = 0.f;
    float m = -1e30f, lsum = 0.f;
    const bf16_t* gk = p.Kn + (size_t)(R0 + (tid >> 4)) * 512 + h * 128 + (tid & 15) * 8;
    const bf16_t* gr = p.kropek + (size_t)(R0 + (tid >> 3)) * 64 + (tid & 7) * 8;
    const bf16_t* gv = p.vT + vbase + (size_t)(tid >> 3) * Sk + (tid & 7) * 8;
    u32x4 rk[2], rr, rv[2];
    const int nt = Sk >> 6;
#pragma unroll
    for (int i = 0; i < 2; ++i) rk[i] = *(const u32x4*)(gk + (size_t)(32 * i) * 512);
    rr = *(const u32x4*)gr;
#pragma unroll
    for (int i = 0; i < 2; ++i) rv[i] = *(const u32x4*)(gv + (size_t)(64 * i) * Sk);
    __syncthreads();
    for (int t = 0; t < nt; ++t) {
#pragma unroll
        for (int i = 0; i < 2; ++i) *(u32x4*)(smem + ((tid & 15) >> 3) * 8192 + lds_off((tid >> 4) + 32 * i, tid & 7)) = rk[i];
        *(u32x4*)(smem + 16384 + lds_off(tid >> 3, tid & 7)) = rr;
#pragma unroll
        for (int i = 0; i < 2; ++i) *(u32x4*)(smem + 24576 + lds_off((tid >> 3) + 64 * i, tid & 7)) = rv[i];
        __syncthreads();
        if (t + 1 < nt) {
            const size_t ko = (size_t)(t + 1) * 64;
#pragma unroll
            for (int i = 0; i < 2; ++i) rk[i] = *(const u32x4*)(gk + (ko + 32 * i) * 512);
            rr = *(const u32x4*)(gr + ko * 64);
#pragma unroll
            for (int i = 0; i < 2; ++i) rv[i] = *(const u32x4*)(gv + (size_t)(64 * i) * Sk + ko);
        }
        f32x16 sacc[2];
#pragma unroll
        for (int kb = 0; kb < 2; ++kb) {
            __builtin_amdgcn_sched_barrier(0);
#pragma unroll
            for (int r = 0; r < 16; ++r) sacc[kb][r] = 0.f;
            const int krow = 32 * kb + perm23(cl);
#pragma unroll
            for (int ks = 0; ks < 12; ++ks) {
                const bf16x8_t kf = __builtin_bit_cast(bf16x8_t, *(const u32x4*)(smem + (ks >> 2) * 8192 + lds_off(krow, 2 * (ks & 3) + hl)));
                sacc[kb] = __builtin_amdgcn_mfma_f32_32x32x16_bf16(kf, qf[ks], sacc[kb], 0, 0, 0);
            }
        }
        float mx = sacc[0][0];
#pragma unroll
        for (int r = 1; r < 16; ++r) mx = fmaxf(mx, sacc[0][r]);
#pragma unroll
        for (int r = 0; r < 16; ++r) mx = fmaxf(mx, sacc[1][r]);
        mx = fmaxf(mx, __shfl_xor(mx, 32));
        const bool resc = !__all(mx - m <= 8.f);
        const float mn = resc ? fmaxf(m, mx) : m, alpha = resc ? __builtin_amdgcn_exp2f(m - mn) : 1.f;
        m = mn;
        float ps = 0.f;
        bf16x8_t pf[2][2];
#pragma unroll
        for (int kb = 0; kb < 2; ++kb)
#pragma unroll
            for (int s2 = 0; s2 < 2; ++s2) {
                float e[8];
#pragma unroll
                for (int j = 0; j < 8; ++j) { e[j] = __builtin_amdgcn_exp2f(sacc[kb][8 * s2 + j] - mn); ps += e[j]; }
                u32x4 w; w.x = pack_bf16(e[0], e[1]); w.y = pack_bf16(e[2], e[3]); w.z = pack_bf16(e[4], e[5]); w.w = pack_bf16(e[6], e[7]);
                pf[kb][s2] = __builtin_bit_cast(bf16x8_t, w);
            }
        lsum = lsum * alpha + ps;
        if (resc) {
#pragma unroll
            for (int d = 0; d < 4; ++d)
#pragma unroll
                for (int r = 0; r < 16; ++r) oacc[d][r] *= alpha;
        }
#pragma unroll
        for (int d = 0; d < 4; ++d) {
            __builtin_amdgcn_sched_barrier(0);
#pragma unroll
            for (int kb = 0; kb < 2; ++kb)
#pragma unroll
                for (int s2 = 0; s2 < 2; ++s2) {
                    const bf16x8_t vf = __builtin_bit_cast(bf16x8_t, *(const u32x4*)(smem + 24576 + lds_off(32 * d + cl, 4 * kb + 2 * s2 + hl)));
                    oacc[d] = __builtin_amdgcn_mfma_f32_32x32x16_bf16(vf, pf[kb][s2], oacc[d], 0, 0, 0);
                }
        }
        __builtin_amdgcn_sched_barrier(0);
        __syncthreads();
    }
    lsum += __shfl_xor(lsum, 32);
    const float inv = 1.f / lsum;
    bf16_t* dst = p.hbuf + (size_t)(T0 + 32 * wid + cl) * 1024 + h * 128 + 4 * hl;
#pragma unroll
    for (int d = 0; d < 4; ++d)
#pragma unroll
        for (int g = 0; g < 4; ++g) {
            uint2 w; w.x = pack_bf16(oacc[d][4 * g] * inv, oacc[d][4 * g + 1] * inv); w.y = pack_bf16(oacc[d][4 * g + 2] * inv, oacc[d][4 * g + 3] * inv);
            *(uint2*)(dst + 32 * d + 8 * g) = w;
        }
}
__device__ void st_attn_s1(const Params& p) {
    for (int item = blockIdx.x; item < N_ATT + N_S1; item += gridDim.x) {
        if (item < N_ATT) {
            attn_item_mfma(p, N_ATT - 1 - item);
        }
        else scan_s1_item(p, item - N_ATT);
    }
}

__device__ void st_scan3(const Params& p) {
    const int tid = tidx();
    float* hf = (float*)smem;
    float* hb = hf + SCH * 256;
    float* o_lru = p.out + 22282240;
    for (int item = blockIdx.x; item < NCHK * 2; item += gridDim.x) {
        const int chunk = item >> 1, cgp = item & 1, T0 = chunk * SCH;
        const TokInfo ti = tokinfo(T0);
        const int nch = ti.S / SCH, cpos = ti.s / SCH, c0 = chunk - cpos;
        const int dir = tid >> 8, ch = cgp * 256 + (tid & 255);
        float hcur = ti.smp ? p.state_lru[((size_t)ti.b * 2 + dir) * 512 + ch] : 0.f;
        if (dir == 0) { for (int cc = 0; cc < cpos; ++cc) { const float2 ab = *(const float2*)(p.agg + (((size_t)(c0 + cc) * 2 + 0) * 512 + ch) * 2); hcur = ab.x * hcur + ab.y; } }
        else { for (int cc = nch - 1; cc > cpos; --cc) { const float2 ab = *(const float2*)(p.agg + (((size_t)(c0 + cc) * 2 + 1) * 512 + ch) * 2); hcur = ab.x * hcur + ab.y; } }
        __syncthreads();
#pragma unroll 8
        for (int i = 0; i < SCH; ++i) {
            const int tl = dir ? SCH - 1 - i : i, T = T0 + tl;
            const float av = 1.f - bf2f(p.a1m[((size_t)T * 2 + dir) * 512 + ch]), bv = bf2f(p.bxb[((size_t)T * 2 + dir) * 512 + ch]);
            hcur = av * hcur + bv;
            (dir ? hb : hf)[tl * 256 + (tid & 255)] = hcur;
        }
        if (!ti.smp) {
            if (dir == 0 && cpos == nch - 1) o_lru[((size_t)ti.b * 2 + 0) * 512 + ch] = hcur;
            if (dir == 1 && cpos == 0) o_lru[((size_t)ti.b * 2 + 1) * 512 + ch] = hcur;
        }
        __syncthreads();
        for (int i = tid; i < SCH * 128; i += NTHR) {
            const int tl = i >> 7, c = (i & 127) * 2, T = T0 + tl, chh = cgp * 256 + c;
            const unsigned ugp = *(const unsigned*)(p.ug + (size_t)T * 512 + chh);
            const float g0 = gelu_tanh(__uint_as_float(ugp << 16)), g1 = gelu_tanh(__uint_as_float(ugp & 0xffff0000u));
            const float2 f = *(const float2*)(hf + tl * 256 + c), bb = *(const float2*)(hb + tl * 256 + c);
            *(unsigned*)(p.hbuf + (size_t)T * 1024 + 512 + chh) = pack_bf16((f.x + bb.x) * g0, (f.y + bb.y) * g1);
        }
    }
}

__device__ void st_gemm_o(const Params& p) {
    pg8::TileOrder S; S.nN = 4; S.total = 80 * 4; S.A = (const char*)p.hbuf; S.B = (const char*)p.wt_o; S.tA = (size_t)256 * 1024 * 2; S.tB = (size_t)256 * 1024 * 2;
    EpiStoreBf16 E; E.O = p.mix; E.ldc = 1024;
    pg8::gemm_phase<EpiStoreBf16, pg8::TileOrder, true, true>((LAS unsigned char*)smem, 1024, 1024, 1024, S, E);
}

__device__ __forceinline__ void ce_desc(float& a, float& b) { const float hi = fmaxf(a, b), lo = fminf(a, b); a = hi; b = lo; }
__device__ __forceinline__ void ins16(float (&top)[16], float x) {
#pragma unroll
    for (int i = 0; i < 16; ++i) { const float hi = fmaxf(top[i], x); x = fminf(top[i], x); top[i] = hi; }
}
__device__ __forceinline__ void bitonic_merge16(float (&v)[16]) {
#pragma unroll
    for (int j = 8; j >= 1; j >>= 1)
#pragma unroll
        for (int i = 0; i < 16; ++i) { const int l = i ^ j; if (l > i) ce_desc(v[i], v[l]); }
}
__device__ __forceinline__ void sort16(float (&v)[16]) {
#pragma unroll
    for (int k = 2; k <= 16; k <<= 1)
#pragma unroll
        for (int j = k >> 1; j >= 1; j >>= 1)
#pragma unroll
            for (int i = 0; i < 16; ++i) { const int l = i ^ j; if (l > i) { if ((i & k) == 0) ce_desc(v[i], v[l]); else ce_desc(v[l], v[i]); } }
}
__device__ __forceinline__ void merge_top16(float (&a)[16], const float (&b)[16]) {
#pragma unroll
    for (int i = 0; i < 16; ++i) a[i] = fmaxf(a[i], b[15 - i]);
    bitonic_merge16(a);
}
#define PKV(x) __uint_as_float(__float_as_uint(x) & 0xffffff80u)
#define CAND(i, j) __uint_as_float((__float_as_uint(PKV(top[0][i]) + PKV(top[1][j])) & 0xffffff00u) | (unsigned)((i) * 16 + (j)))
__device__ void st_peer_topk(const Params& p, int l) {
    __builtin_amdgcn_sched_barrier(0);
    const int half = tidx() >> 8, lane = tidx() & 63, wid = (tidx() >> 6) & 3, hl = lane >> 5, cl = lane & 31;
    for (int item = blockIdx.x; item < 80 * 8; item += gridDim.x) {
        const int lt = item >> 3, h = lt & 7, tm = 2 * ((lt >> 3) * 8 + (item & 7)) + half;
        const int T = tm * 128 + 32 * wid + cl;
        float top[2][16];
#pragma unroll
        for (int pp = 0; pp < 2; ++pp) {
            f32x16 acc[4][1];
            gemm_acc<4, 1, 1, 4>(p.keysb[l] + (size_t)(h * 2 + pp) * 128 * 128, 128, p.qp + (size_t)tm * 128 * 2048 + h * 256 + pp * 128, 2048, 128, acc);
#pragma unroll
            for (int i = 0; i < 4; ++i) {
                __builtin_amdgcn_sched_barrier(0);
                float g[16];
#pragma unroll
                for (int r = 0; r < 16; ++r) {
                    const int n = ACC_ROW(4, 0, i, r, hl);
                    g[r] = __uint_as_float((__float_as_uint(acc[i][0][r]) & 0xffffff80u) | (unsigned)n);
                }
                sort16(g);
                if (i == 0) {
#pragma unroll
                    for (int r = 0; r < 16; ++r) top[pp][r] = g[r];
                } else merge_top16(top[pp], g);
            }
            __builtin_amdgcn_sched_barrier(0);
            float oth[16];
#pragma unroll
            for (int i = 0; i < 16; ++i) oth[i] = __shfl_xor(top[pp][i], 32);
            merge_top16(top[pp], oth);
        }
        __builtin_amdgcn_sched_barrier(0);
        float fv[16], t2[16];
#pragma unroll
        for (int j = 0; j < 16; ++j) fv[j] = CAND(0, j);
        t2[15] = -INFINITY;
#pragma unroll
        for (int i = 1; i < 16; ++i) t2[i - 1] = CAND(i, 0);
        merge_top16(fv, t2);
        t2[0] = CAND(1, 1); t2[1] = CAND(1, 2); t2[2] = CAND(1, 3); t2[3] = CAND(1, 4); t2[4] = CAND(1, 5); t2[5] = CAND(1, 6); t2[6] = CAND(1, 7);
        t2[7] = CAND(2, 1); t2[8] = CAND(2, 2); t2[9] = CAND(2, 3); t2[10] = CAND(2, 4); t2[11] = CAND(3, 1); t2[12] = CAND(3, 2); t2[13] = CAND(3, 3);
        t2[14] = CAND(4, 1); t2[15] = CAND(4, 2);
        sort16(t2);
        merge_top16(fv, t2);
        ins16(fv, CAND(5, 1)); ins16(fv, CAND(6, 1)); ins16(fv, CAND(7, 1));
        unsigned* tab = (unsigned*)(smem + half * 65536) + (size_t)(tidx() & 255) * 8;
#pragma unroll
        for (int k = 0; k < 4; ++k) {
            tab[k] = (__float_as_uint(top[0][4 * k]) & 127u) | ((__float_as_uint(top[0][4 * k + 1]) & 127u) << 8) | ((__float_as_uint(top[0][4 * k + 2]) & 127u) << 16) | ((__float_as_uint(top[0][4 * k + 3]) & 127u) << 24);
            tab[4 + k] = (__float_as_uint(top[1][4 * k]) & 127u) | ((__float_as_uint(top[1][4 * k + 1]) & 127u) << 8) | ((__float_as_uint(top[1][4 * k + 2]) & 127u) << 16) | ((__float_as_uint(top[1][4 * k + 3]) & 127u) << 24);
        }
        const u8_t* tabb = (const u8_t*)tab;
        int fe[16];
#pragma unroll
        for (int i = 0; i < 16; ++i) {
            const unsigned code = __float_as_uint(fv[i]) & 255u;
            fe[i] = (int)tabb[code >> 4] * 128 + (int)tabb[16 + (code & 15u)];
            fv[i] = __uint_as_float(__float_as_uint(fv[i]) & 0xffffff00u);
        }
        float sum = 0.f, ev[16];
#pragma unroll
        for (int i = 0; i < 16; ++i) { ev[i] = __expf(fv[i] - fv[0]); sum += ev[i]; }
        const float inv = 1.f / sum;
        if (hl == 0) {
            float4* gp = (float4*)(p.gates + (size_t)T * 128 + h * 16); int4* ep = (int4*)(p.eidx + (size_t)T * 128 + h * 16);
#pragma unroll
            for (int i = 0; i < 4; ++i) { gp[i] = make_float4(ev[4 * i] * inv, ev[4 * i + 1] * inv, ev[4 * i + 2] * inv, ev[4 * i + 3] * inv); ep[i] = make_int4(fe[4 * i], fe[4 * i + 1], fe[4 * i + 2], fe[4 * i + 3]); }
        }
    }
}

__device__ void st_gemm_pq(const Params& p, int l) {
    pg8::TileOrder S; S.nN = 8; S.total = 80 * 8; S.A = (const char*)p.hbuf; S.B = (const char*)p.wt_pq[l]; S.tA = (size_t)256 * 1024 * 2; S.tB = (size_t)256 * 1024 * 2;
    EpiStoreBf16 E; E.O = p.qp; E.ldc = 2048;
    pg8::gemm_phase<EpiStoreBf16, pg8::TileOrder, true, true>((LAS unsigned char*)smem, 1024, 1024, 1024, S, E);
    asm volatile("s_waitcnt vmcnt(0)" ::: "memory");
    __syncthreads();
    st_peer_topk(p, l);
}

#define GT_TPW 10
#define GT_WAVE_LDS 12288
#define FP4X(dw, b) __builtin_amdgcn_cvt_scalef32_pk_f32_fp4(dw, 1.0f, b)
#define FP4B(dw, b) __builtin_amdgcn_cvt_scalef32_pk_bf16_fp4(dw, 1.0f, b)
__device__ void st_peer_gather(const Params& p, int l) {
    const int lane = tidx() & 63, wid = __builtin_amdgcn_readfirstlane(tidx() >> 6), g = lane >> 3, pc = lane & 7;
    const u8_t* U = p.u8[l]; const u8_t* V = p.v8[l]; const float* SU = p.su[l]; const float* SV = p.sv[l];
    const bool b0 = (lane & 1) != 0, b1 = (lane & 2) != 0, b2 = (lane & 4) != 0, b3 = (lane & 8) != 0;
    const int stride = gridDim.x * NWV, Tfirst = blockIdx.x * NWV + wid;
    const int ka = 16 * g + pc, kb = ka + 8;
    LAS unsigned* eo_l = (LAS unsigned*)(smem + wid * GT_WAVE_LDS);
    LAS float* zw_l = (LAS float*)(smem + wid * GT_WAVE_LDS + GT_TPW * 512);
    LAS unsigned char* wq_l = (LAS unsigned char*)(smem + wid * GT_WAVE_LDS + GT_TPW * 1024);
    LAS float* tsc_l = (LAS float*)(smem + wid * GT_WAVE_LDS + GT_TPW * 1152);
    const int vj = lane & 15, vg = lane >> 4;
    unsigned selb[4];
#pragma unroll
    for (int bb = 0; bb < 4; ++bb) selb[bb] = (0x0C0C0C0Cu & ~(0xFFu << (8 * (lane & 3)))) | ((unsigned)bb << (8 * (lane & 3)));
#pragma unroll 1
    for (int Tr = Tfirst; Tr < T_TOK; Tr += stride * GT_TPW) {
#pragma unroll
        for (int k = 0; k < GT_TPW; ++k) {
            const int T = Tr + k * stride;
            if (T < T_TOK) { const int2 e = *(const int2*)(p.eidx + (size_t)T * 128 + 2 * lane); *(LAS u32x2*)(eo_l + k * 128 + 2 * lane) = (u32x2){(unsigned)e.x * 512u, (unsigned)e.y * 512u}; }
        }
        __builtin_amdgcn_wave_barrier();
#pragma unroll 1
        for (int c = 0; c < 4; ++c) {
#pragma unroll 1
            for (int k = 0; k < GT_TPW; ++k) {
                const int T = Tr + k * stride;
                if (T >= T_TOK) break;
                u32x4 eo[4];
#pragma unroll
                for (int q = 0; q < 4; ++q) eo[q] = *(LAS const u32x4*)(eo_l + k * 128 + 16 * g + 4 * q);
                const u32x4 hh4 = *(const u32x4*)(p.hqh + (size_t)T * 128 + c * 32 + pc * 4), hl4 = *(const u32x4*)(p.hql + (size_t)T * 128 + c * 32 + pc * 4);
                u32x4 r[16];
#pragma unroll
                for (int i = 0; i < 16; ++i) r[i] = *(const u32x4*)(U + (eo[i >> 2][i & 3] + (unsigned)(c * 128 + pc * 16)));
                float za = 0.f, zb = 0.f;
                if (c > 0) { za = zw_l[k * 128 + ka]; zb = zw_l[k * 128 + kb]; }
#pragma unroll
                for (int hh = 0; hh < 2; ++hh) {
                    float d[8];
#pragma unroll
                    for (int ii = 0; ii < 8; ++ii) {
                        int ah = 0, al = 0;
#pragma unroll
                        for (int q = 0; q < 4; ++q) { ah = __builtin_amdgcn_sdot8((int)r[8 * hh + ii][q], (int)hh4[q], ah, false); al = __builtin_amdgcn_sdot8((int)r[8 * hh + ii][q], (int)hl4[q], al, false); }
                        d[ii] = (float)(ah * 16 + al);
                    }
                    float a4[4], a2[2];
#pragma unroll
                    for (int j = 0; j < 4; ++j) { const float kp = b2 ? d[j + 4] : d[j], sn = b2 ? d[j] : d[j + 4]; a4[j] = kp + DPP_F(sn, 0x141); }
#pragma unroll
                    for (int j = 0; j < 2; ++j) { const float kp = b1 ? a4[j + 2] : a4[j], sn = b1 ? a4[j] : a4[j + 2]; a2[j] = kp + DPP_F(sn, 0x4E); }
                    const float kp = b0 ? a2[1] : a2[0], sn = b0 ? a2[0] : a2[1];
                    const float z = kp + DPP_F(sn, 0xB1);
                    if (hh == 0) za += z; else zb += z;
                }
                if (c < 3) { zw_l[k * 128 + ka] = za; zw_l[k * 128 + kb] = zb; }
                else {
                    const unsigned ea = eo_l[k * 128 + ka] >> 9, eb = eo_l[k * 128 + kb] >> 9;
                    const float ga = p.gates[(size_t)T * 128 + ka], gb = p.gates[(size_t)T * 128 + kb];
                    const float hs = p.hsc[T];
                    const float wa = ga * gelu_tanh(za * (SU[ea] * hs)) * SV[ea], wb = gb * gelu_tanh(zb * (SU[eb] * hs)) * SV[eb];
                    const float wmax = wave_max(fmaxf(fabsf(wa), fabsf(wb)));
                    const float winv = wmax > 0.f ? 127.f / wmax : 0.f;
                    const float qa = rintf(wa * winv), qb = rintf(wb * winv);
                    wq_l[k * 128 + ka] = (unsigned char)(int)qa; wq_l[k * 128 + kb] = (unsigned char)(int)qb;
                    const float qs = wave_sum(qa + qb);
                    if (lane == 0) { tsc_l[k * 2] = wmax * (1.f / 127.f); tsc_l[k * 2 + 1] = 8.f * qs; }
                }
            }
        }
        __builtin_amdgcn_wave_barrier();
#pragma unroll 1
        for (int c = 0; c < 4; ++c) {
#pragma unroll 1
            for (int k = 0; k < GT_TPW; ++k) {
                const int T = Tr + k * stride;
                if (T >= T_TOK) break;
                i32x4 acc[4];
#pragma unroll
                for (int a = 0; a < 4; ++a) acc[a] = (i32x4){0, 0, 0, 0};
#pragma unroll
                for (int hf = 0; hf < 2; ++hf) {
                    u32x4 eo[4];
#pragma unroll
                    for (int q = 0; q < 4; ++q) eo[q] = *(LAS const u32x4*)(eo_l + k * 128 + 32 * vg + 16 * hf + 4 * q);
                    const u32x4 W = *(LAS const u32x4*)(wq_l + k * 128 + 32 * vg + 16 * hf);
                    u32x2 r[16];
#pragma unroll
                    for (int i = 0; i < 16; ++i) r[i] = *(const u32x2*)(V + (eo[i >> 2][i & 3] + (unsigned)(c * 128 + vj * 8)));
#pragma unroll
                    for (int i = 0; i < 16; ++i) {
                        i32x4 B, A;
                        B[0] = (int)(r[i][0] & 0x0F0F0F0Fu); B[1] = (int)((r[i][0] >> 4) & 0x0F0F0F0Fu); B[2] = (int)(r[i][1] & 0x0F0F0F0Fu); B[3] = (int)((r[i][1] >> 4) & 0x0F0F0F0Fu);
                        const unsigned sw = __builtin_amdgcn_perm(0u, W[i >> 2], selb[i & 3]);
#pragma unroll
                        for (int d = 0; d < 4; ++d) A[d] = ((vj >> 2) == d) ? (int)sw : 0;
                        acc[i & 3] = __builtin_amdgcn_mfma_i32_16x16x64_i8(A, B, acc[i & 3], 0, 0, 0);
                    }
                }
                const i32x4 tot = (acc[0] + acc[1]) + (acc[2] + acc[3]);
                const float sc = tsc_l[k * 2], c8 = tsc_l[k * 2 + 1];
                *(uint2*)(p.mix + (size_t)T * 1024 + c * 256 + vj * 16 + vg * 4) = make_uint2(pack_bf16(((float)tot[0] - c8) * sc, ((float)tot[1] - c8) * sc), pack_bf16(((float)tot[2] - c8) * sc, ((float)tot[3] - c8) * sc));
            }
        }
        __builtin_amdgcn_wave_barrier();
    }
    asm volatile("s_waitcnt vmcnt(0)" ::: "memory");
#pragma unroll 1
    for (int T = Tfirst; T < T_TOK; T += stride) {
        const TokInfo ti = tokinfo(T);
        const int cb = lane * 16;
        float o16[16];
        { const uint4* op = (const uint4*)(p.mix + (size_t)T * 1024 + cb); float t8[8]; unpack8(op[0], t8);
#pragma unroll
          for (int j = 0; j < 8; ++j) o16[j] = t8[j];
          unpack8(op[1], t8);
#pragma unroll
          for (int j = 0; j < 8; ++j) o16[8 + j] = t8[j]; }
        bf16_t* xr = p.xres + (size_t)T * 1024 + cb;
        const float* gt = modv(p, l, ti.mi, 5) + cb;
        float xn[16]; float ss = 0.f;
        { const uint4* xp = (const uint4*)xr; float t8[8]; unpack8(xp[0], t8);
#pragma unroll
          for (int j = 0; j < 8; ++j) xn[j] = t8[j] + gt[j] * o16[j];
          unpack8(xp[1], t8);
#pragma unroll
          for (int j = 0; j < 8; ++j) xn[8 + j] = t8[j] + gt[8 + j] * o16[8 + j]; }
#pragma unroll
        for (int j = 0; j < 16; ++j) ss += xn[j] * xn[j];
        ss = wave_sum(ss);
        const float rstd = rsqrtf(ss * (1.f / 1024.f) + 1e-6f);
        if (l == 0) {
#pragma unroll
            for (int j = 0; j < 1; ++j) { uint4* xw = (uint4*)xr;
                xw[0] = make_uint4(pack_bf16(xn[0], xn[1]), pack_bf16(xn[2], xn[3]), pack_bf16(xn[4], xn[5]), pack_bf16(xn[6], xn[7]));
                xw[1] = make_uint4(pack_bf16(xn[8], xn[9]), pack_bf16(xn[10], xn[11]), pack_bf16(xn[12], xn[13]), pack_bf16(xn[14], xn[15])); }
            const float* sh = modv(p, 1, ti.mi, 0) + cb; const float* sc = modv(p, 1, ti.mi, 1) + cb; const float* gg = p.g_mix[1] + cb;
            unsigned w[8];
#pragma unroll
            for (int j = 0; j < 8; ++j) w[j] = pack_bf16(xn[2 * j] * rstd * gg[2 * j] * (1.f + sc[2 * j]) + sh[2 * j], xn[2 * j + 1] * rstd * gg[2 * j + 1] * (1.f + sc[2 * j + 1]) + sh[2 * j + 1]);
            uint4* dd = (uint4*)(p.h3 + (size_t)T * 1024 + cb);
            dd[0] = make_uint4(w[0], w[1], w[2], w[3]); dd[1] = make_uint4(w[4], w[5], w[6], w[7]);
        } else {
            const float* gg = p.g_final + cb;
            float* y = p.out + (size_t)T * 1024 + cb;
#pragma unroll
            for (int j = 0; j < 4; ++j) *(float4*)(y + 4 * j) = make_float4(xn[4 * j] * rstd * gg[4 * j], xn[4 * j + 1] * rstd * gg[4 * j + 1], xn[4 * j + 2] * rstd * gg[4 * j + 2], xn[4 * j + 3] * rstd * gg[4 * j + 3]);
        }
    }
}

__device__ void st_gemm_pool(const Params& p) {
    struct OrderPool {
        const char* A; const char* B;
        __device__ __forceinline__ bool next(int i, pg8::Unit& u) const {
            const int item = blockIdx.x + i * gridDim.x; if (item >= 80 * 4) return false;
            const int lt = item >> 3; u.pn = lt & 3; u.pm = (lt >> 2) * 8 + (item & 7);
            u.A = A + (size_t)u.pm * 256 * 1024 * 2 + (size_t)u.pn * 256 * 2; u.B = B + (size_t)u.pn * 256 * 256 * 2; return true;
        }
    } S; S.A = (const char*)p.h3; S.B = (const char*)p.wt_pool;
    EpiStoreBf16 E; E.O = p.mix; E.ldc = 1024;
    pg8::gemm_phase<EpiStoreBf16, OrderPool, true, true>((LAS unsigned char*)smem, 1024, 256, 256, S, E);
}

__device__ __forceinline__ void run_stage(const Params& p, int s) {
#ifdef ONLY_STAGE
    if (s != ONLY_STAGE) return;
#endif
    switch (s) {
        case 0: st_prologue(p); break;
        case 1: st_norm<0>(p, 0, 0, p.g_mix[0], p.hbuf); break;
        case 2: st_gemm1(p); break;
        case 3: st_postproj(p); break;
        case 4: st_gemm234(p); break;
        case 18: st_gates(p); break;
        case 5: st_attn_s1(p); break;
        case 6: st_scan3(p); break;
        case 7: st_gemm_o(p); break;
        case 8: st_resnorm<1>(p, 0); break;
        case 9: st_gemm_pq(p, 0); break;
        case 11: st_peer_gather(p, 0); break;
        case 13: st_gemm_pool(p); break;
        case 14: st_resnorm<0>(p, 1); break;
        case 15: st_gemm_pq(p, 1); break;
        case 17: st_peer_gather(p, 1); break;
        default: break;
    }
}

__global__ void __launch_bounds__(NTHR, 2) fwd_mega(Params p) {
    cg::grid_group grid = cg::this_grid();
    volatile LAS unsigned* st = (volatile LAS unsigned*)(smem + 131072);
    if (threadIdx.x == 0) { st[0] = 0; st[1] = 0; st[2] = 0; st[3] = 0; }
    wtab_init();
    __syncthreads();
    XcdBarrier b = xcd_barrier_post(p.bar, st);
    if (p.bar == nullptr) grid.sync();
#ifndef REP_MASK
#define REP_MASK 0
#endif
#define MK_ST(k) run_stage(p, k); if ((REP_MASK >> (k)) & 1) { xcd_barrier(b); run_stage(p, k); } if ((k) != 17) xcd_barrier(b);
    MK_ST(0) MK_ST(1) MK_ST(2) MK_ST(3) run_stage(p, 4); MK_ST(18) MK_ST(5) MK_ST(6) MK_ST(7) MK_ST(8) MK_ST(9) MK_ST(11) MK_ST(13) MK_ST(14) MK_ST(15) MK_ST(17)
}

extern "C" void kernel_launch(void* const* d_in, const int* in_sizes, int n_in, void* d_out, int out_size, void* d_ws, size_t ws_size, hipStream_t stream) {
    constexpr size_t kDynLds = 131072 + 512;
    static int grid_blocks = 0;
    if (!grid_blocks) {
        int dev = 0, cus = 0, per_cu = 0;
        (void)hipGetDevice(&dev);
        (void)hipDeviceGetAttribute(&cus, hipDeviceAttributeMultiprocessorCount, dev);
        (void)hipFuncSetAttribute((const void*)fwd_mega, hipFuncAttributeMaxDynamicSharedMemorySize, (int)kDynLds);
        (void)hipOccupancyMaxActiveBlocksPerMultiprocessor(&per_cu, fwd_mega, NTHR, kDynLds);
        if (per_cu > 1) per_cu = 1;
        if (per_cu < 1) per_cu = 1;
        grid_blocks = cus * per_cu;
    }
    Params p{};
    const float* const* in = (const float* const*)d_in;
    p.x_prompt = in[0]; p.x_sample = in[1]; p.cache_ckv = in[2]; p.cache_krope = in[3]; p.state_lru = in[4]; p.c = in[5]; p.c_ctx = in[6];
    p.w_mod[0] = in[7]; p.b_mod[0] = in[8]; p.w_mod[1] = in[9]; p.b_mod[1] = in[10];
    p.g_mix[0] = in[11]; p.g_ffn[0] = in[12]; p.g_mix[1] = in[13]; p.g_ffn[1] = in[14];
    p.w_in = in[15]; p.g_q = in[16]; p.w_uq = in[17]; p.g_kv = in[18]; p.w_ukv = in[19]; p.conv_w = in[20]; p.conv_b = in[21];
    p.w_rg = in[22]; p.b_rg = in[23]; p.w_ig = in[24]; p.b_ig = in[25]; p.lam = in[26]; p.w_o = in[27]; p.w_pool = in[28]; p.s_pool = in[29];
    p.peer_wq[0] = in[30]; p.peer_keys[0] = in[31]; p.peer_u[0] = in[32]; p.peer_v[0] = in[33];
    p.peer_wq[1] = in[34]; p.peer_keys[1] = in[35]; p.peer_u[1] = in[36]; p.peer_v[1] = in[37];
    p.g_final = in[38];
    p.out = (float*)d_out;
    char* base = (char*)d_ws; size_t off = 0;
    auto take = [&](size_t bytes) { char* r = base + off; off += (bytes + 255) & ~(size_t)255; return r; };
    const size_t MiB = 1u << 20;
    p.bar = (unsigned*)take(16384);
    p.mod = (float*)take((size_t)2 * 9 * 6144 * 4);
    p.ropetab = (float*)take(3072 * 4); p.spl = (float*)take(1024 * 4);
    p.wt_in = (bf16_t*)take((size_t)NW_IN * 2); p.wt_uq = (bf16_t*)take((size_t)NW_UQ * 2); p.wt_ukv = (bf16_t*)take((size_t)NW_UKV * 2);
    p.wt_gate = (bf16_t*)take((size_t)NW_GATE * 2); p.wt_o = (bf16_t*)take((size_t)NW_O * 2); p.wt_pool = (bf16_t*)take((size_t)NW_POOL * 2);
    p.wt_pq[0] = (bf16_t*)take((size_t)NW_PQ * 2); p.wt_pq[1] = (bf16_t*)take((size_t)NW_PQ * 2);
    p.keysb[0] = (bf16_t*)take((size_t)NW_KEYS * 2); p.keysb[1] = (bf16_t*)take((size_t)NW_KEYS * 2);
    for (int l = 0; l < 2; ++l) { p.u8[l] = (u8_t*)take(16 * MiB); p.v8[l] = (u8_t*)take(16 * MiB); p.su[l] = (float*)take(65536); p.sv[l] = (float*)take(65536); }
    char* regX = take(80 * MiB);
    char* regQ = take(80 * MiB);
    char* regH = take(40 * MiB);
    p.P = (bf16_t*)regX; p.a = (float*)regX; p.a1m = (bf16_t*)regX; p.xres = (bf16_t*)regX;
    p.bxb = (bf16_t*)regQ; p.q = (bf16_t*)(regQ + 40 * MiB); p.agg = (float*)(regQ + 70 * MiB); p.qp = (bf16_t*)regQ; p.h3 = (bf16_t*)regQ;
    p.hbuf = (bf16_t*)regH;
    p.cqn = (bf16_t*)take((size_t)T_TOK * 384 * 2); p.ckvk = (bf16_t*)take((size_t)R_KEYS * 256 * 2); p.kropek = (bf16_t*)take((size_t)R_KEYS * 64 * 2);
    p.xc = (bf16_t*)take((size_t)T_TOK * 512 * 2); p.ug = (bf16_t*)take((size_t)T_TOK * 512 * 2);
    p.mix = p.xc;
    p.Kn = (bf16_t*)take((size_t)R_KEYS * 512 * 2); p.vT = (bf16_t*)take((size_t)R_KEYS * 512 * 2);
    p.zbuf = (float*)p.vT; p.wbuf = p.zbuf + (size_t)T_TOK * 128;
    p.hqh = (unsigned*)p.cqn; p.hql = (unsigned*)p.ckvk; p.hsc = (float*)p.kropek;
    p.gates = (float*)p.Kn; p.eidx = (int*)((char*)p.Kn + (size_t)T_TOK * 128 * 4);
    if (off > ws_size) fprintf(stderr, "workspace too small: need %zu have %zu\n", off, ws_size);
    (void)hipMemsetAsync(d_ws, 0, 16384, stream);
    void* args[] = {&p};
    hipError_t e = hipLaunchCooperativeKernel((void*)fwd_mega, dim3(grid_blocks), dim3(NTHR), args, kDynLds, stream);
    if (e != hipSuccess) fprintf(stderr, "cooperative launch failed: %s (grid %d)\n", hipGetErrorString(e), grid_blocks);
}
```

Baseline: 1.584 ms.

## Add group-local barriers, XCD-aware token mapping, bf16 precomputed modulation, sliding pool sums

Introduces per-group barriers that replace the full XCD barrier between several stages when a runtime check confirms each block group sits on a single XCD, and remaps token ranges so each group works on its own tokens. Precomputes fused gain*(1+scale) modulation vectors in bf16 and caches them per request to cut redundant loads. Replaces the windowed pool sum with a sliding-window update, adds software prefetch in the final residual loop, rotates the order of prologue items per block, and adds new 128x128 GEMM helpers. This is a broad mix of changes that adds complexity and relies on the assumed block-to-XCD placement, falling back to the old barrier when the check fails.

```diff
diff --git a/kernel.hip b/kernel.hip
--- a/kernel.hip
+++ b/kernel.hip
@@ -27,6 +27,10 @@
 #define XB_TOP      3328
 #define XB_TOPGEN   3392
 #define XCD_BAR_WORDS 3456
+#define XB_STEAL    3584
+#define XB_CLAIM    3840
+#define XB_GMASK    8
+#define XB_GCNT(g)  (136 + 16 * (g))
 #define XB_SPIN_CAP (1u << 22)
 __device__ __forceinline__ unsigned xb_ld(unsigned* p)              { return __hip_atomic_load(p, __ATOMIC_RELAXED, __HIP_MEMORY_SCOPE_AGENT); }
 __device__ __forceinline__ unsigned xb_add(unsigned* p, unsigned v) { return __hip_atomic_fetch_add(p, v, __ATOMIC_RELAXED, __HIP_MEMORY_SCOPE_AGENT); }
@@ -82,6 +86,20 @@
     __syncthreads();
 }
 
+__device__ __forceinline__ void grp_barrier(unsigned* bar) {
+    asm volatile("s_waitcnt vmcnt(0)" ::: "memory");
+    __syncthreads();
+    if (tidx() == 0) {
+        unsigned* c = &bar[XB_GCNT(blockIdx.x & 7)];
+        const unsigned old = xb_add(c, 1u), tgt = (old / 32u + 1u) * 32u;
+        XB_SPIN(xb_ld(c) < tgt, bar);
+        __builtin_amdgcn_fence(__ATOMIC_ACQUIRE, "agent");
+        asm volatile("s_waitcnt vmcnt(0)" ::: "memory");
+    }
+    __syncthreads();
+}
+#define FAST_GROUPS() (__builtin_amdgcn_readfirstlane((int)((volatile LAS unsigned*)(smem + 131072))[2]) != 0)
+
 struct Params {
     const float *x_prompt, *x_sample, *cache_ckv, *cache_krope, *state_lru, *c, *c_ctx;
     const float *w_mod[2], *b_mod[2], *g_mix[2], *g_ffn[2];
@@ -89,20 +107,21 @@
     const float *peer_wq[2], *peer_keys[2], *peer_u[2], *peer_v[2];
     const float* g_final;
     float* out;
-    unsigned* bar; float* mod; float* ropetab;
+    unsigned* bar; float* mod; bf16_t* modb; float* ropetab;
     bf16_t *wt_in, *wt_uq, *wt_ukv, *wt_gate, *wt_o, *wt_pool, *wt_pq[2], *keysb[2];
     u8_t *u8[2], *v8[2]; float *su[2], *sv[2];
     bf16_t *hbuf, *P, *cqn, *ckvk, *kropek, *xc, *ug, *q, *Kn, *vT, *bxb, *qp, *h3;
     float *a, *agg, *gates; int* eidx; bf16_t* xres;
-    bf16_t* mix; float *zbuf, *wbuf; unsigned *hqh, *hql; float* hsc; float* spl; bf16_t* a1m;
+    bf16_t* mix; float *zbuf, *wbuf; unsigned *hqh, *hql; float* hsc; float* spl; bf16_t* a1m; unsigned* abx;
 };
 
 extern __shared__ __attribute__((aligned(16))) unsigned char smem[];
 #define WTAB_OFF (131072 + 64)
+#define TKTAB_OFF (131072 + 512)
 __device__ __forceinline__ int hw_wave_slot() { return (int)(__builtin_amdgcn_s_getreg(0x2804) & 63u); }
-__device__ __forceinline__ void wtab_init() { if ((threadIdx.x & 63) == 0) ((volatile int*)(smem + WTAB_OFF))[hw_wave_slot()] = (int)(threadIdx.x >> 6); }
+__device__ __forceinline__ void wtab_init() { if ((threadIdx.x & 63) == 0) ((volatile LAS int*)(smem + WTAB_OFF))[hw_wave_slot()] = (int)(threadIdx.x >> 6); }
 __device__ __forceinline__ int tidx() {
-    const int w = __builtin_amdgcn_readfirstlane(((volatile int*)(smem + WTAB_OFF))[hw_wave_slot()]);
+    const int w = __builtin_amdgcn_readfirstlane(((volatile LAS int*)(smem + WTAB_OFF))[hw_wave_slot()]);
     return (w << 6) | (int)__builtin_amdgcn_mbcnt_hi(~0u, __builtin_amdgcn_mbcnt_lo(~0u, 0u));
 }
 __device__ __forceinline__ float bf2f(bf16_t v) { return __uint_as_float(((unsigned)v) << 16); }
@@ -144,6 +163,7 @@
 }
 __device__ __forceinline__ const float* x_in_row(const Params& p, int T) { return T < T_CTX ? p.x_prompt + (size_t)T * 1024 : p.x_sample + (size_t)(T - T_CTX) * 1024; }
 __device__ __forceinline__ const float* modv(const Params& p, int l, int mi, int j) { return p.mod + ((size_t)(l * 9 + mi) * 6 + j) * 1024; }
+__device__ __forceinline__ const bf16_t* modvb(const Params& p, int l, int mi, int j) { return p.modb + ((size_t)(l * 9 + mi) * 6 + j) * 1024; }
 
 __device__ __forceinline__ void unpack8(const uint4 r, float (&f)[8]) {
     f[0] = __uint_as_float(r.x << 16); f[1] = __uint_as_float(r.x & 0xffff0000u);
@@ -163,7 +183,8 @@
 template <class Epi, class Sched, bool ALIGN_EPI, bool SP2>
 __device__ __forceinline__ void gemm_phase(LAS unsigned char* lds, const int lda, const int ldb, const int K, const Sched& S, const Epi& E) {
     __builtin_amdgcn_sched_barrier(0);
-    const int tid = tidx(), wid = __builtin_amdgcn_readfirstlane(tid >> 6), lane = tid & 63, wr = wid >> 2, wc = wid & 3, fr = lane & 15, fq = lane >> 4;
+    int tid = tidx(); asm volatile("" : "+v"(tid));
+    const int wid = __builtin_amdgcn_readfirstlane(tid >> 6), lane = tid & 63, wr = wid >> 2, wc = wid & 3, fr = lane & 15, fq = lane >> 4;
     const int nt = K / BK;
     unsigned voffA[2], voffB[2];
 #pragma unroll
@@ -342,6 +363,52 @@
         __syncthreads();
     }
 }
+template <int TM, int TN, int WM, int WN>
+__device__ __forceinline__ void gemm128_issue(const bf16_t* __restrict__ As, int lda, const bf16_t* __restrict__ Bs, int ldb) {
+    const int tid = tidx() & 255, lane = tid & 63, wid = tid >> 6;
+    unsigned char* sm = smem + (tidx() >> 8) * 65536;
+    const int srow0 = wid * 32 + (lane >> 3), pc = lane & 7;
+    unsigned char* lbase = sm + wid * 4096 + lane * 16;
+#pragma unroll
+    for (int i = 0; i < 4; ++i) {
+        const int row = srow0 + 8 * i, lc = pc ^ ((row >> 1) & 7);
+        const bf16_t* ga = As + (size_t)row * lda + lc * 8; const bf16_t* gb = Bs + (size_t)row * ldb + lc * 8;
+#pragma unroll
+        for (int kt = 0; kt < 2; ++kt) {
+            __builtin_amdgcn_global_load_lds((const unsigned*)(ga + kt * 64), (unsigned*)(lbase + kt * 32768 + i * 1024), 16, 0, 0);
+            __builtin_amdgcn_global_load_lds((const unsigned*)(gb + kt * 64), (unsigned*)(lbase + kt * 32768 + 16384 + i * 1024), 16, 0, 0);
+        }
+    }
+}
+template <int TM, int TN, int WM, int WN>
+__device__ __forceinline__ void gemm128_compute(f32x16 (&acc)[TM][TN]) {
+    static_assert(TM * WM == 4 && TN * WN == 4 && WM * WN == 4, "tile is 128 x 128, 4 waves");
+    const int tid = tidx() & 255, lane = tid & 63, wid = tid >> 6, wm = wid / WN, wn = wid % WN, hl = lane >> 5, cl = lane & 31;
+    unsigned char* sm = smem + (tidx() >> 8) * 65536;
+#pragma unroll
+    for (int i = 0; i < TM; ++i)
+#pragma unroll
+        for (int j = 0; j < TN; ++j)
+#pragma unroll
+            for (int r = 0; r < 16; ++r) acc[i][j][r] = 0.f;
+    asm volatile("s_waitcnt vmcnt(0)" ::: "memory");
+    __syncthreads();
+#pragma unroll
+    for (int kt = 0; kt < 2; ++kt)
+#pragma unroll
+        for (int ks = 0; ks < 4; ++ks) {
+            bf16x8_t af[TM], bfr[TN];
+#pragma unroll
+            for (int i = 0; i < TM; ++i) af[i] = __builtin_bit_cast(bf16x8_t, *(const u32x4*)(sm + kt * 32768 + lds_off(32 * (TM * wm + i) + cl, 2 * ks + hl)));
+#pragma unroll
+            for (int j = 0; j < TN; ++j) bfr[j] = __builtin_bit_cast(bf16x8_t, *(const u32x4*)(sm + kt * 32768 + 16384 + lds_off(32 * (TN * wn + j) + cl, 2 * ks + hl)));
+#pragma unroll
+            for (int i = 0; i < TM; ++i)
+#pragma unroll
+                for (int j = 0; j < TN; ++j) acc[i][j] = __builtin_amdgcn_mfma_f32_32x32x16_bf16(af[i], bfr[j], acc[i][j], 0, 0, 0);
+        }
+    __syncthreads();
+}
 #define ACC_ROW(TMv, wm, i, r, hl) (32 * ((TMv) * (wm) + (i)) + ((r) & 3) + 8 * ((r) >> 2) + 4 * (hl))
 #define ACC_COL(TNv, wn, j, cl)    (32 * ((TNv) * (wn) + (j)) + (cl))
 
@@ -419,10 +486,12 @@
     tr_tile(p.peer_wq[1], 2048, 2048, p.wt_pq[1], 1024, (t % 16) * 64, (t / 16) * 64);
 }
 
-__device__ void st_prologue(const Params& p) {
+__device__ __forceinline__ void st_prologue(const Params& p) {
     const int tid = tidx(), lane = tid & 63, wid = tid >> 6;
     const int n_items = N_ADA + N_TR / 2 + N_CONV_ITEMS + N_FP8_ITEMS;
-    for (int item = blockIdx.x; item < n_items; item += gridDim.x) {
+    const int n_mine = (n_items - (int)blockIdx.x + (int)gridDim.x - 1) / (int)gridDim.x, rot = ((int)(blockIdx.x >> 3) * 7 + (int)(blockIdx.x & 7) * 2) % max(n_mine, 1);
+    for (int it = 0; it < n_mine; ++it) {
+        const int ii = it + rot < n_mine ? it + rot : it + rot - n_mine, item = blockIdx.x + ii * gridDim.x;
         if (item < N_ADA) {
             float* svec = (float*)smem;
             float* red = (float*)(smem + 9 * 4096);
@@ -457,7 +526,10 @@
                 float v = 0.f;
 #pragma unroll
                 for (int w8 = 0; w8 < 8; ++w8) v += red[(w8 * 9 + b) * 32 + c];
-                p.mod[(size_t)(ll * 9 + b) * 6144 + cc] = v + p.b_mod[ll][cc];
+                const float mv = v + p.b_mod[ll][cc];
+                p.mod[(size_t)(ll * 9 + b) * 6144 + cc] = mv;
+                const int jj = cc >> 10, col = cc & 1023;
+                p.modb[(size_t)(ll * 9 + b) * 6144 + cc] = f2bf(jj == 1 ? p.g_mix[ll][col] * (1.f + mv) : (jj == 4 ? p.g_ffn[ll][col] * (1.f + mv) : mv));
             }
         } else if (item < N_ADA + N_TR / 2) {
             tr_item(p, (item - N_ADA) * 2 + (tid >> 8));
@@ -474,7 +546,7 @@
 #pragma unroll
             for (int r = 0; r < 4; ++r)
 #pragma unroll
-                for (int j = 0; j < 4; ++j) f[r][j] = __builtin_nontemporal_load((const f32x4v*)(src + (size_t)r * 1024 + 4 * j));
+                for (int j = 0; j < 4; ++j) f[r][j] = *(const f32x4v*)(src + (size_t)r * 1024 + 4 * j);
 #pragma unroll
             for (int r = 0; r < 4; ++r) {
                 float am = 0.f, sq = 0.f;
@@ -523,13 +595,21 @@
 }
 
 template <int FIRST>
-__device__ void st_resnorm(const Params& p, int l) {
-    const int lane = tidx() & 63, wid = tidx() >> 6, stride = gridDim.x * NWV;
-    for (int T0 = blockIdx.x * NWV + wid; T0 < T_TOK; T0 += 2 * stride) {
+__device__ __forceinline__ void st_resnorm(const Params& p, int l) {
+    const bool fastg = FAST_GROUPS();
+    const int lane = tidx() & 63, wid = tidx() >> 6, per = (T_TOK + gridDim.x * NWV - 1) / (gridDim.x * NWV), gq = blockIdx.x & 7;
+    const int Tb = fastg ? ((blockIdx.x >> 3) * NWV + wid) * per : (blockIdx.x * NWV + wid) * per, Te = min(Tb + per, fastg ? 2560 : T_TOK);
+    const int Tmap = fastg ? ((((Tb >> 8) * 8 + gq) << 8) + (Tb & 255)) - Tb : 0, rbrk = fastg ? (Tb | 255) : 0x7fffffff;
+#define RN_TOK(r_) ((r_) + Tmap + ((r_) > rbrk ? 7 * 256 : 0))
+    int cur_mi = -1; float gtv[16], gsc[16], shv[16];
+    float pa[16]; int pT = -2;
+#pragma unroll
+    for (int j = 0; j < 16; ++j) pa[j] = 0.f;
+    for (int T0 = Tb; T0 < Te; T0 += 2) {
         float4 xa[2][4]; uint4 xb[2][2]; uint4 ma[2][2];
 #pragma unroll
         for (int u = 0; u < 2; ++u) {
-            const int T = min(T0 + u * stride, T_TOK - 1);
+            const int T = RN_TOK(min(T0 + u, Te - 1));
             const uint4* mp = (const uint4*)(p.mix + (size_t)T * 1024 + lane * 16);
             if (FIRST) { const float* x0 = x_in_row(p, T) + lane * 16;
 #pragma unroll
@@ -539,11 +619,16 @@
         }
 #pragma unroll
         for (int u = 0; u < 2; ++u) {
-            const int T = T0 + u * stride;
-            if (T < T_TOK) {
+            if (T0 + u < Te) {
+                const int T = RN_TOK(T0 + u);
                 const TokInfo ti = tokinfo(T);
                 bf16_t* xr = p.xres + (size_t)T * 1024 + lane * 16;
-                const float* gt = modv(p, l, ti.mi, 2) + lane * 16;
+                if (ti.mi != cur_mi) {
+                    cur_mi = ti.mi;
+                    const float* gt = modv(p, l, ti.mi, 2) + lane * 16; const float* sh = modv(p, l, ti.mi, 3) + lane * 16; const float* sc = modv(p, l, ti.mi, 4) + lane * 16; const float* gg = p.g_ffn[l] + lane * 16;
+#pragma unroll
+                    for (int j = 0; j < 16; ++j) { gtv[j] = FIRST ? gt[j] : gt[j] * p.s_pool[lane * 16 + j]; gsc[j] = gg[j] * (1.f + sc[j]); shv[j] = sh[j]; }
+                }
                 float x0v[16];
                 if (FIRST) {
 #pragma unroll
@@ -563,7 +648,18 @@
                 if (!FIRST) {
                     const int W = 2 << (lane >> 4), wlo = max(ti.s - (W >> 1), 0), whi = min(ti.s + (W >> 1), ti.S);
                     const bf16_t* base = p.mix + (size_t)(T - ti.s) * 1024 + lane * 16;
-                    float pa[16];
+                    if (T == pT + 1 && ti.s > 0) {
+                        const int tin = ti.s + (W >> 1) - 1, tout = ti.s - 1 - (W >> 1);
+                        uint4 a0 = make_uint4(0u, 0u, 0u, 0u), a1 = a0, b0 = a0, b1 = a0;
+                        if (tin < ti.S) { const uint4* rp = (const uint4*)(base + (size_t)tin * 1024); a0 = rp[0]; a1 = rp[1]; }
+                        if (tout >= 0) { const uint4* rp = (const uint4*)(base + (size_t)tout * 1024); b0 = rp[0]; b1 = rp[1]; }
+                        float ta[8], tb[8]; unpack8(a0, ta); unpack8(b0, tb);
+#pragma unroll
+                        for (int j = 0; j < 8; ++j) pa[j] += ta[j] - tb[j];
+                        unpack8(a1, ta); unpack8(b1, tb);
+#pragma unroll
+                        for (int j = 0; j < 8; ++j) pa[8 + j] += ta[j] - tb[j];
+                    } else {
 #pragma unroll
                     for (int j = 0; j < 16; ++j) pa[j] = 0.f;
 #pragma unroll 1
@@ -584,17 +680,15 @@
 #pragma unroll
                             for (int j = 0; j < 8; ++j) pa[8 + j] += t8[j]; }
                     }
+                    }
+                    pT = T;
                     const float winv = 1.f / (float)(whi - wlo);
 #pragma unroll
                     for (int j = 0; j < 16; ++j) m[j] = pa[j] * winv - m[j];
                 }
                 float v[16]; float ss = 0.f;
 #pragma unroll
-                for (int j = 0; j < 4; ++j) {
-                    float4 g = *(const float4*)(gt + 4 * j);
-                    if (!FIRST) { const float4 sp = *(const float4*)(p.s_pool + lane * 16 + 4 * j); g.x *= sp.x; g.y *= sp.y; g.z *= sp.z; g.w *= sp.w; }
-                    v[4 * j] = x0v[4 * j] + g.x * m[4 * j]; v[4 * j + 1] = x0v[4 * j + 1] + g.y * m[4 * j + 1]; v[4 * j + 2] = x0v[4 * j + 2] + g.z * m[4 * j + 2]; v[4 * j + 3] = x0v[4 * j + 3] + g.w * m[4 * j + 3];
-                }
+                for (int j = 0; j < 16; ++j) v[j] = x0v[j] + gtv[j] * m[j];
                 { uint4* xw = (uint4*)xr;
                   xw[0] = make_uint4(pack_bf16(v[0], v[1]), pack_bf16(v[2], v[3]), pack_bf16(v[4], v[5]), pack_bf16(v[6], v[7]));
                   xw[1] = make_uint4(pack_bf16(v[8], v[9]), pack_bf16(v[10], v[11]), pack_bf16(v[12], v[13]), pack_bf16(v[14], v[15])); }
@@ -602,10 +696,9 @@
                 for (int j = 0; j < 16; ++j) ss += v[j] * v[j];
                 ss = wave_sum(ss);
                 const float rstd = rsqrtf(ss * (1.f / 1024.f) + 1e-6f);
-                const float* sh = modv(p, l, ti.mi, 3) + lane * 16; const float* sc = modv(p, l, ti.mi, 4) + lane * 16; const float* gg = p.g_ffn[l] + lane * 16;
                 float hval[16]; float hm = 0.f;
 #pragma unroll
-                for (int j = 0; j < 16; ++j) { hval[j] = v[j] * rstd * gg[j] * (1.f + sc[j]) + sh[j]; hm = fmaxf(hm, fabsf(hval[j])); }
+                for (int j = 0; j < 16; ++j) { hval[j] = v[j] * rstd * gsc[j] + shv[j]; hm = fmaxf(hm, fabsf(hval[j])); }
                 unsigned w[8];
 #pragma unroll
                 for (int j = 0; j < 8; ++j) w[j] = pack_bf16(hval[2 * j], hval[2 * j + 1]);
@@ -629,9 +722,9 @@
 }
 
 template <int SRC>
-__device__ void st_norm(const Params& p, int l, int which, const float* g, bf16_t* dst) {
+__device__ __forceinline__ void st_norm(const Params& p, int l, int which, const float* g, bf16_t* dst) {
     const int lane = tidx() & 63, wid = tidx() >> 6, stride = gridDim.x * NWV;
-    for (int T0 = blockIdx.x * NWV + wid; T0 < T_TOK; T0 += 2 * stride) {
+    for (int T0 = FAST_GROUPS() ? (int)(blockIdx.x & 7) * 256 + (int)(blockIdx.x >> 3) * NWV + wid : (int)blockIdx.x * NWV + wid; T0 < T_TOK; T0 += 2 * stride) {
         float v[2][16];
 #pragma unroll
         for (int u = 0; u < 2; ++u) {
@@ -650,10 +743,23 @@
                 for (int j = 0; j < 16; ++j) ss += v[u][j] * v[u][j];
                 ss = wave_sum(ss);
                 const float rstd = rsqrtf(ss * (1.f / 1024.f) + 1e-6f);
-                const float* sh = modv(p, l, ti.mi, which ? 3 : 0) + lane * 16; const float* sc = modv(p, l, ti.mi, which ? 4 : 1) + lane * 16; const float* gg = g + lane * 16;
+                const uint4* shp = (const uint4*)(modvb(p, l, ti.mi, which ? 3 : 0) + lane * 16); const uint4* gsp = (const uint4*)(modvb(p, l, ti.mi, which ? 4 : 1) + lane * 16);
+                float shv[16], gsc[16];
+                { float t8[8]; unpack8(shp[0], t8);
+#pragma unroll
+                  for (int j = 0; j < 8; ++j) shv[j] = t8[j];
+                  unpack8(shp[1], t8);
+#pragma unroll
+                  for (int j = 0; j < 8; ++j) shv[8 + j] = t8[j];
+                  unpack8(gsp[0], t8);
+#pragma unroll
+                  for (int j = 0; j < 8; ++j) gsc[j] = t8[j];
+                  unpack8(gsp[1], t8);
+#pragma unroll
+                  for (int j = 0; j < 8; ++j) gsc[8 + j] = t8[j]; }
                 unsigned w[8];
 #pragma unroll
-                for (int j = 0; j < 8; ++j) w[j] = pack_bf16(v[u][2 * j] * rstd * gg[2 * j] * (1.f + sc[2 * j]) + sh[2 * j], v[u][2 * j + 1] * rstd * gg[2 * j + 1] * (1.f + sc[2 * j + 1]) + sh[2 * j + 1]);
+                for (int j = 0; j < 8; ++j) w[j] = pack_bf16(v[u][2 * j] * rstd * gsc[2 * j] + shv[2 * j], v[u][2 * j + 1] * rstd * gsc[2 * j + 1] + shv[2 * j + 1]);
                 uint4* d = (uint4*)(dst + (size_t)T * 1024 + lane * 16);
                 d[0] = make_uint4(w[0], w[1], w[2], w[3]); d[1] = make_uint4(w[4], w[5], w[6], w[7]);
             }
@@ -678,23 +784,35 @@
             }
     }
 };
-__device__ void st_gemm1(const Params& p) {
+__device__ __forceinline__ void st_gemm1(const Params& p) {
     pg8::TileOrder S; S.nN = 7; S.total = 80 * 7; S.A = (const char*)p.hbuf; S.B = (const char*)p.wt_in; S.tA = (size_t)256 * 1024 * 2; S.tB = (size_t)256 * 1024 * 2;
     EpiStoreBf16 E; E.O = p.P; E.ldc = 1792;
     pg8::gemm_phase<EpiStoreBf16, pg8::TileOrder, true, true>((LAS unsigned char*)smem, 1024, 1024, 1024, S, E);
 }
 
-__device__ void st_postproj(const Params& p) {
+__device__ __forceinline__ void st_postproj(const Params& p) {
     const int lane = tidx() & 63, wid = tidx() >> 6;
     float* o_ckv = p.out + 20971520, *o_kr = p.out + 22020096;
-    for (int T = blockIdx.x * NWV + wid; T < T_TOK; T += gridDim.x * NWV) {
+#define PP_LOAD(Tx_, CQ, CK, KR, TAP, UG) do { const TokInfo tx_ = tokinfo(Tx_); const bf16_t* px_ = p.P + (size_t)(Tx_) * 1792; \
+        CQ = make_uint4(0u, 0u, 0u, 0u); CK = CQ; KR = CQ; \
+        if (lane < 48) CQ = *(const uint4*)(px_ + lane * 8); \
+        if (lane < 32) CK = *(const uint4*)(px_ + 384 + lane * 8); \
+        if (lane < 8) KR = *(const uint4*)(px_ + 640 + lane * 8); \
+        _Pragma("unroll") for (int k = 0; k < 4; ++k) { const int s2_ = tx_.s + k - 2; TAP[k] = make_uint4(0u, 0u, 0u, 0u); if (s2_ >= 0 && s2_ < tx_.S) TAP[k] = *(const uint4*)(p.P + (size_t)((Tx_) + k - 2) * 1792 + 704 + lane * 8); } \
+        UG = *(const uint4*)(px_ + 1216 + lane * 8); } while (0)
+    const int pstr = gridDim.x * NWV;
+    uint4 n_cq, n_ck, n_kr, n_tap[4], n_ug;
+    { const int Tf = min((int)blockIdx.x * NWV + wid, T_TOK - 1); PP_LOAD(Tf, n_cq, n_ck, n_kr, n_tap, n_ug); }
+#pragma unroll 1
+    for (int T = blockIdx.x * NWV + wid; T < T_TOK; T += pstr) {
         const TokInfo ti = tokinfo(T);
         const bf16_t* Pr = p.P + (size_t)T * 1792;
+        const uint4 r_cq = n_cq, r_ck = n_ck, r_kr = n_kr, r_ug = n_ug; uint4 r_tap[4];
+#pragma unroll
+        for (int k = 0; k < 4; ++k) r_tap[k] = n_tap[k];
+        { const int Tn = T + pstr < T_TOK ? T + pstr : T; PP_LOAD(Tn, n_cq, n_ck, n_kr, n_tap, n_ug); }
         float cq[8], ck[8];
-#pragma unroll
-        for (int j = 0; j < 8; ++j) { cq[j] = 0.f; ck[j] = 0.f; }
-        if (lane < 48) unpack8(*(const uint4*)(Pr + lane * 8), cq);
-        if (lane < 32) unpack8(*(const uint4*)(Pr + 384 + lane * 8), ck);
+        unpack8(r_cq, cq); unpack8(r_ck, ck);
         float s1 = 0.f, s2 = 0.f;
 #pragma unroll
         for (int j = 0; j < 8; ++j) { s1 += cq[j] * cq[j]; s2 += ck[j] * ck[j]; }
@@ -714,7 +832,7 @@
             if (!ti.smp) { float4* d = (float4*)(o_ckv + (size_t)T * 256 + lane * 8); d[0] = make_float4(y[0], y[1], y[2], y[3]); d[1] = make_float4(y[4], y[5], y[6], y[7]); }
         }
         if (lane < 8) {
-            float v[8]; unpack8(*(const uint4*)(Pr + 640 + lane * 8), v);
+            float v[8]; unpack8(r_kr, v);
             float y[8];
             if (ti.smp) {
                 const int gr = ti.s >> 6, gc = ti.s & 63;
@@ -741,14 +859,14 @@
             for (int k = 0; k < 4; ++k) {
                 const int s2i = ti.s + k - 2;
                 if (s2i >= 0 && s2i < ti.S) {
-                    float u[8]; unpack8(*(const uint4*)(p.P + (size_t)(T + k - 2) * 1792 + 704 + ch), u);
+                    float u[8]; unpack8(r_tap[k], u);
                     const float4 a = *(const float4*)(p.conv_w + k * 512 + ch), b = *(const float4*)(p.conv_w + k * 512 + ch + 4);
                     y[0] += a.x * u[0]; y[1] += a.y * u[1]; y[2] += a.z * u[2]; y[3] += a.w * u[3]; y[4] += b.x * u[4]; y[5] += b.y * u[5]; y[6] += b.z * u[6]; y[7] += b.w * u[7];
                 }
             }
             uint4 o; o.x = pack_bf16(y[0], y[1]); o.y = pack_bf16(y[2], y[3]); o.z = pack_bf16(y[4], y[5]); o.w = pack_bf16(y[6], y[7]);
             *(uint4*)(p.xc + (size_t)T * 512 + ch) = o;
-            *(uint4*)(p.ug + (size_t)T * 512 + ch) = *(const uint4*)(Pr + 1216 + ch);
+            *(uint4*)(p.ug + (size_t)T * 512 + ch) = r_ug;
         }
     }
 }
@@ -777,7 +895,7 @@
     }
 };
 #define N_G4 (160 * 16)
-__device__ void st_gemm234(const Params& p) {
+__device__ __forceinline__ void st_gemm234(const Params& p) {
     {
         pg8::TileOrder S; S.nN = 3; S.total = 80 * 3; S.A = (const char*)p.cqn; S.B = (const char*)p.wt_uq; S.tA = (size_t)256 * 384 * 2; S.tB = (size_t)256 * 384 * 2;
         EpiStoreBf16 E; E.O = p.q; E.ldc = 768;
@@ -802,22 +920,30 @@
     }
 }
 
-__device__ void st_gates(const Params& p) {
+__device__ __forceinline__ void st_gates(const Params& p) {
     const int half = tidx() >> 8, lane = tidx() & 63, wid = (tidx() >> 6) & 3, wm = wid >> 1, wn = wid & 1, hl = lane >> 5, cl = lane & 31;
     for (int item = blockIdx.x; item < N_G4 / 2; item += gridDim.x) {
         f32x16 acc[2][2];
         const int lt = (item >> 3) * 2 + half, tj = lt & 3, nb = (lt >> 2) & 3, tm = (lt >> 4) * 8 + (item & 7);
         gemm_acc<2, 2, 2, 2>(p.wt_gate + ((size_t)nb * 512 + tj * 128) * 128, 128, p.xc + (size_t)tm * 128 * 512 + nb * 128, 512, 128, acc);
         const int dir = tj >> 1, dg = (tj & 1) * 2 + wm;
+        float4 brg4[4], big4[4], sp4[4]; uint2 xr8[4][2];
 #pragma unroll
         for (int gq = 0; gq < 4; ++gq) {
             const int ch0 = nb * 128 + dg * 32 + 8 * gq + 4 * hl;
-            const float4 brg = *(const float4*)(p.b_rg + dir * 512 + ch0), big = *(const float4*)(p.b_ig + dir * 512 + ch0), sp = *(const float4*)(p.spl + dir * 512 + ch0);
+            brg4[gq] = *(const float4*)(p.b_rg + dir * 512 + ch0); big4[gq] = *(const float4*)(p.b_ig + dir * 512 + ch0); sp4[gq] = *(const float4*)(p.spl + dir * 512 + ch0);
+#pragma unroll
+            for (int j = 0; j < 2; ++j) xr8[gq][j] = *(const uint2*)(p.xc + (size_t)(tm * 128 + 64 * wn + 32 * j + cl) * 512 + ch0);
+        }
+#pragma unroll
+        for (int gq = 0; gq < 4; ++gq) {
+            const int ch0 = nb * 128 + dg * 32 + 8 * gq + 4 * hl;
+            const float4 brg = brg4[gq], big = big4[gq], sp = sp4[gq];
             const float br[4] = {brg.x, brg.y, brg.z, brg.w}, bi[4] = {big.x, big.y, big.z, big.w}, spv[4] = {sp.x, sp.y, sp.z, sp.w};
 #pragma unroll
             for (int j = 0; j < 2; ++j) {
                 const int T = tm * 128 + 64 * wn + 32 * j + cl;
-                const uint2 xr = *(const uint2*)(p.xc + (size_t)T * 512 + ch0);
+                const uint2 xr = xr8[gq][j];
                 const float xv[4] = {__uint_as_float(xr.x << 16), __uint_as_float(xr.x & 0xffff0000u), __uint_as_float(xr.y << 16), __uint_as_float(xr.y & 0xffff0000u)};
                 float am[4], bx[4];
 #pragma unroll
@@ -828,8 +954,7 @@
                     am[e] = 1.f - av;
                     bx[e] = __builtin_amdgcn_sqrtf(fmaxf(1.f - av * av, 0.f)) * ig * xv[e];
                 }
-                *(uint2*)(p.a1m + ((size_t)T * 2 + dir) * 512 + ch0) = make_uint2(pack_bf16(am[0], am[1]), pack_bf16(am[2], am[3]));
-                *(uint2*)(p.bxb + ((size_t)T * 2 + dir) * 512 + ch0) = make_uint2(pack_bf16(bx[0], bx[1]), pack_bf16(bx[2], bx[3]));
+                *(uint4*)(p.abx + ((size_t)T * 2 + dir) * 512 + ch0) = make_uint4(pack_bf16(am[0], bx[0]), pack_bf16(am[1], bx[1]), pack_bf16(am[2], bx[2]), pack_bf16(am[3], bx[3]));
             }
         }
     }
@@ -839,21 +964,45 @@
 #define SCH 64
 #define NCHK (T_TOK / SCH)
 #define N_S1 (NCHK * 2)
-__device__ void scan_s1_item(const Params& p, int it) {
+__device__ __forceinline__ void scan_s1_item(const Params& p, int it) {
     const int chunk = it >> 1, dc = (it & 1) * 512 + tidx(), dir = dc >> 9, ch = dc & 511;
     const int T0 = chunk * SCH;
     float A = 1.f, B = 0.f;
 #pragma unroll 8
     for (int i = 0; i < SCH; ++i) {
         const int T = dir ? (T0 + SCH - 1 - i) : (T0 + i);
-        const float av = 1.f - bf2f(p.a1m[((size_t)T * 2 + dir) * 512 + ch]), bv = bf2f(p.bxb[((size_t)T * 2 + dir) * 512 + ch]);
+        const unsigned wab = p.abx[((size_t)T * 2 + dir) * 512 + ch];
+        const float av = 1.f - __uint_as_float(wab << 16), bv = __uint_as_float(wab & 0xffff0000u);
         A *= av; B = B * av + bv;
     }
     *(float2*)(p.agg + (((size_t)chunk * 2 + dir) * 512 + ch) * 2) = make_float2(A, B);
 }
 
+template <int NI>
+__device__ __forceinline__ void scan_s1_multi(const Params& p, int it0, int it1, int it2, int it3) {
+    const int its[4] = {it0, it1, it2, it3};
+    const unsigned* ap[NI]; ptrdiff_t st[NI]; float A[NI], B[NI];
+#pragma unroll
+    for (int n = 0; n < NI; ++n) {
+        const int chunk = its[n] >> 1, dir = its[n] & 1, ch = tidx(), T0 = chunk * SCH;
+        ap[n] = p.abx + ((size_t)(dir ? T0 + SCH - 1 : T0) * 2 + dir) * 512 + ch; st[n] = dir ? -1024 : 1024;
+        A[n] = 1.f; B[n] = 0.f;
+    }
+#pragma unroll 8
+    for (int i = 0; i < SCH; ++i) {
+#pragma unroll
+        for (int n = 0; n < NI; ++n) {
+            const unsigned wab = ap[n][(ptrdiff_t)i * st[n]];
+            const float av = 1.f - __uint_as_float(wab << 16), bv = __uint_as_float(wab & 0xffff0000u);
+            A[n] *= av; B[n] = B[n] * av + bv;
+        }
+    }
+#pragma unroll
+    for (int n = 0; n < NI; ++n) { const int chunk = its[n] >> 1, dir = its[n] & 1; *(float2*)(p.agg + (((size_t)chunk * 2 + dir) * 512 + tidx()) * 2) = make_float2(A[n], B[n]); }
+}
+
 __device__ __forceinline__ int perm23(int r) { return (r & 0x13) | ((r & 4) << 1) | ((r & 8) >> 1); }
-__device__ void attn_item_mfma(const Params& p, int it) {
+__device__ __forceinline__ void attn_item_mfma(const Params& p, int it) {
     int seq, h, qb, Sk, T0, R0; size_t vbase;
     if (it < 64) { seq = it >> 2; h = it & 3; qb = 0; Sk = 256; T0 = seq * 256; R0 = seq * 256; vbase = (size_t)(seq * 4 + h) * 128 * 256; }
     else { const int u = it - 64; seq = u >> 5; h = (u >> 3) & 3; qb = u & 7; Sk = 2304; T0 = T_CTX + seq * 2048 + qb * 256; R0 = T_CTX + seq * 2304; vbase = (size_t)T_CTX * 512 + (size_t)(seq * 4 + h) * 128 * 2304; }
@@ -978,7 +1127,14 @@
             *(uint2*)(dst + 32 * d + 8 * g) = w;
         }
 }
-__device__ void st_attn_s1(const Params& p) {
+__device__ __forceinline__ void st_attn_s1(const Params& p) {
+    if (gridDim.x == 256) {
+        attn_item_mfma(p, 64 + (int)(blockIdx.x & 7) * 32 + (int)(blockIdx.x >> 3));
+        if (blockIdx.x < 64) attn_item_mfma(p, 63 - (int)blockIdx.x);
+        else { const int j = (int)blockIdx.x - 64;
+               if (j < 64) scan_s1_multi<4>(p, j, j + 192, j + 384, 576 + j); else scan_s1_multi<3>(p, j, j + 192, j + 384, 0); }
+        return;
+    }
     for (int item = blockIdx.x; item < N_ATT + N_S1; item += gridDim.x) {
         if (item < N_ATT) {
             attn_item_mfma(p, N_ATT - 1 - item);
@@ -987,24 +1143,37 @@
     }
 }
 
-__device__ void st_scan3(const Params& p) {
+__device__ __forceinline__ void st_scan3(const Params& p) {
     const int tid = tidx();
     float* hf = (float*)smem;
     float* hb = hf + SCH * 256;
     float* o_lru = p.out + 22282240;
-    for (int item = blockIdx.x; item < NCHK * 2; item += gridDim.x) {
+    const bool fastg = FAST_GROUPS();
+    for (int it = fastg ? (int)(blockIdx.x >> 3) : (int)blockIdx.x; it < (fastg ? 80 : NCHK * 2); it += fastg ? 32 : (int)gridDim.x) {
+        const int item = fastg ? ((((it >> 3) * 8 + (int)(blockIdx.x & 7)) * 4 + ((it >> 1) & 3)) << 1) + (it & 1) : it;
         const int chunk = item >> 1, cgp = item & 1, T0 = chunk * SCH;
         const TokInfo ti = tokinfo(T0);
         const int nch = ti.S / SCH, cpos = ti.s / SCH, c0 = chunk - cpos;
         const int dir = tid >> 8, ch = cgp * 256 + (tid & 255);
         float hcur = ti.smp ? p.state_lru[((size_t)ti.b * 2 + dir) * 512 + ch] : 0.f;
-        if (dir == 0) { for (int cc = 0; cc < cpos; ++cc) { const float2 ab = *(const float2*)(p.agg + (((size_t)(c0 + cc) * 2 + 0) * 512 + ch) * 2); hcur = ab.x * hcur + ab.y; } }
-        else { for (int cc = nch - 1; cc > cpos; --cc) { const float2 ab = *(const float2*)(p.agg + (((size_t)(c0 + cc) * 2 + 1) * 512 + ch) * 2); hcur = ab.x * hcur + ab.y; } }
+        {
+            const int cnt = dir ? nch - 1 - cpos : cpos, cstart = dir ? nch - 1 : 0, cstep = dir ? -1 : 1;
+            const float* ap = p.agg + (((size_t)(c0 + cstart) * 2 + dir) * 512 + ch) * 2;
+            const ptrdiff_t astep = (ptrdiff_t)cstep * 2 * 512 * 2;
+            for (int j0 = 0; j0 < cnt; j0 += 16) {
+                float2 ab[16];
+#pragma unroll
+                for (int j = 0; j < 16; ++j) ab[j] = (j0 + j < cnt) ? *(const float2*)(ap + (ptrdiff_t)(j0 + j) * astep) : make_float2(1.f, 0.f);
+#pragma unroll
+                for (int j = 0; j < 16; ++j) hcur = ab[j].x * hcur + ab[j].y;
+            }
+        }
         __syncthreads();
 #pragma unroll 8
         for (int i = 0; i < SCH; ++i) {
             const int tl = dir ? SCH - 1 - i : i, T = T0 + tl;
-            const float av = 1.f - bf2f(p.a1m[((size_t)T * 2 + dir) * 512 + ch]), bv = bf2f(p.bxb[((size_t)T * 2 + dir) * 512 + ch]);
+            const unsigned wab = p.abx[((size_t)T * 2 + dir) * 512 + ch];
+            const float av = 1.f - __uint_as_float(wab << 16), bv = __uint_as_float(wab & 0xffff0000u);
             hcur = av * hcur + bv;
             (dir ? hb : hf)[tl * 256 + (tid & 255)] = hcur;
         }
@@ -1013,17 +1182,23 @@
             if (dir == 1 && cpos == 0) o_lru[((size_t)ti.b * 2 + 1) * 512 + ch] = hcur;
         }
         __syncthreads();
-        for (int i = tid; i < SCH * 128; i += NTHR) {
-            const int tl = i >> 7, c = (i & 127) * 2, T = T0 + tl, chh = cgp * 256 + c;
-            const unsigned ugp = *(const unsigned*)(p.ug + (size_t)T * 512 + chh);
-            const float g0 = gelu_tanh(__uint_as_float(ugp << 16)), g1 = gelu_tanh(__uint_as_float(ugp & 0xffff0000u));
-            const float2 f = *(const float2*)(hf + tl * 256 + c), bb = *(const float2*)(hb + tl * 256 + c);
-            *(unsigned*)(p.hbuf + (size_t)T * 1024 + 512 + chh) = pack_bf16((f.x + bb.x) * g0, (f.y + bb.y) * g1);
-        }
-    }
-}
-
-__device__ void st_gemm_o(const Params& p) {
+        uint4 nug = *(const uint4*)(p.ug + (size_t)(T0 + (tid >> 5)) * 512 + cgp * 256 + (tid & 31) * 8);
+#pragma unroll 1
+        for (int i = tid; i < SCH * 32; i += NTHR) {
+            const int tl = i >> 5, c = (i & 31) * 8, T = T0 + tl, chh = cgp * 256 + c;
+            const uint4 cug = nug;
+            { const int in_ = i + NTHR < SCH * 32 ? i + NTHR : i; nug = *(const uint4*)(p.ug + (size_t)(T0 + (in_ >> 5)) * 512 + cgp * 256 + (in_ & 31) * 8); }
+            float ugf[8]; unpack8(cug, ugf);
+            const f32x4v f0 = *(const f32x4v*)(hf + tl * 256 + c), f1 = *(const f32x4v*)(hf + tl * 256 + c + 4), b0 = *(const f32x4v*)(hb + tl * 256 + c), b1 = *(const f32x4v*)(hb + tl * 256 + c + 4);
+            float o[8];
+#pragma unroll
+            for (int j = 0; j < 4; ++j) { o[j] = (f0[j] + b0[j]) * gelu_tanh(ugf[j]); o[4 + j] = (f1[j] + b1[j]) * gelu_tanh(ugf[4 + j]); }
+            *(uint4*)(p.hbuf + (size_t)T * 1024 + 512 + chh) = make_uint4(pack_bf16(o[0], o[1]), pack_bf16(o[2], o[3]), pack_bf16(o[4], o[5]), pack_bf16(o[6], o[7]));
+        }
+    }
+}
+
+__device__ __forceinline__ void st_gemm_o(const Params& p) {
     pg8::TileOrder S; S.nN = 4; S.total = 80 * 4; S.A = (const char*)p.hbuf; S.B = (const char*)p.wt_o; S.tA = (size_t)256 * 1024 * 2; S.tB = (size_t)256 * 1024 * 2;
     EpiStoreBf16 E; E.O = p.mix; E.ldc = 1024;
     pg8::gemm_phase<EpiStoreBf16, pg8::TileOrder, true, true>((LAS unsigned char*)smem, 1024, 1024, 1024, S, E);
@@ -1055,17 +1230,47 @@
 }
 #define PKV(x) __uint_as_float(__float_as_uint(x) & 0xffffff80u)
 #define CAND(i, j) __uint_as_float((__float_as_uint(PKV(top[0][i]) + PKV(top[1][j])) & 0xffffff00u) | (unsigned)((i) * 16 + (j)))
-__device__ void st_peer_topk(const Params& p, int l) {
+__device__ __forceinline__ void st_peer_topk(const Params& p, int l) {
     __builtin_amdgcn_sched_barrier(0);
     const int half = tidx() >> 8, lane = tidx() & 63, wid = (tidx() >> 6) & 3, hl = lane >> 5, cl = lane & 31;
-    for (int item = blockIdx.x; item < 80 * 8; item += gridDim.x) {
+#define TK_TM(item_) (2 * ((((item_) >> 3) >> 3) * 8 + ((item_) & 7)) + half)
+#define TK_ISSUE(item_, pp_) gemm128_issue<4, 1, 1, 4>(p.keysb[l] + (size_t)((((item_) >> 3) & 7) * 2 + (pp_)) * 128 * 128, 128, p.qp + (size_t)TK_TM(item_) * 128 * 2048 + (((item_) >> 3) & 7) * 256 + (pp_) * 128, 2048)
+    const int G = gridDim.x, bid = blockIdx.x;
+    const bool steal = (G == 256);
+    const int n_units = steal ? 3 : (80 * 8 - bid + G - 1) / G;
+    volatile LAS unsigned* dec = (volatile LAS unsigned*)(smem + 131072) + 3;
+#define TK_UNIT(i_) (steal ? (bid < 128 ? ((i_) < 2 ? bid + 256 * ((i_) + 1) : bid) : ((i_) < 2 ? bid + 256 * (i_) : bid - 128)) : bid + (i_) * G)
+    if (n_units > 0) TK_ISSUE(TK_UNIT(0), 0);
+    for (int ui = 0; ui < n_units; ++ui) {
+        const int item = TK_UNIT(ui);
+        if (steal && ui == 2) {
+            if (tidx() == 0) {
+                const int pr = bid & 127;
+                unsigned* fl = p.bar + XB_STEAL + l * 128 + pr; unsigned* cl_ = p.bar + XB_CLAIM + l * 128 + pr;
+                unsigned take = 0u;
+                if (bid < 128) take = (atomicCAS(cl_, 0u, 1u) == 0u) ? 1u : 0u;
+                else {
+                    XB_SPIN(xb_ld(fl) == 0u, p.bar);
+                    if (xb_ld(fl) == 1u + xb_xcc_id()) take = (atomicCAS(cl_, 0u, 2u) == 0u) ? 1u : 0u;
+                }
+                if (take) { __builtin_amdgcn_fence(__ATOMIC_ACQUIRE, "agent"); asm volatile("s_waitcnt vmcnt(0)" ::: "memory"); }
+                *dec = take;
+            }
+            __syncthreads();
+            const unsigned take = *dec;
+            __syncthreads();
+            if (!take) break;
+            TK_ISSUE(item, 0);
+        }
         const int lt = item >> 3, h = lt & 7, tm = 2 * ((lt >> 3) * 8 + (item & 7)) + half;
         const int T = tm * 128 + 32 * wid + cl;
         float top[2][16];
 #pragma unroll
         for (int pp = 0; pp < 2; ++pp) {
             f32x16 acc[4][1];
-            gemm_acc<4, 1, 1, 4>(p.keysb[l] + (size_t)(h * 2 + pp) * 128 * 128, 128, p.qp + (size_t)tm * 128 * 2048 + h * 256 + pp * 128, 2048, 128, acc);
+            gemm128_compute<4, 1, 1, 4>(acc);
+            if (pp == 0) TK_ISSUE(item, 1);
+            else if (ui + 1 < n_units && !(steal && ui + 1 == 2)) TK_ISSUE(TK_UNIT(ui + 1), 0);
 #pragma unroll
             for (int i = 0; i < 4; ++i) {
                 __builtin_amdgcn_sched_barrier(0);
@@ -1101,7 +1306,7 @@
         sort16(t2);
         merge_top16(fv, t2);
         ins16(fv, CAND(5, 1)); ins16(fv, CAND(6, 1)); ins16(fv, CAND(7, 1));
-        unsigned* tab = (unsigned*)(smem + half * 65536) + (size_t)(tidx() & 255) * 8;
+        unsigned* tab = (unsigned*)(smem + TKTAB_OFF + half * 8192) + (size_t)(tidx() & 255) * 8;
 #pragma unroll
         for (int k = 0; k < 4; ++k) {
             tab[k] = (__float_as_uint(top[0][4 * k]) & 127u) | ((__float_as_uint(top[0][4 * k + 1]) & 127u) << 8) | ((__float_as_uint(top[0][4 * k + 2]) & 127u) << 16) | ((__float_as_uint(top[0][4 * k + 3]) & 127u) << 24);
@@ -1127,12 +1332,14 @@
     }
 }
 
-__device__ void st_gemm_pq(const Params& p, int l) {
+__device__ __forceinline__ void st_gemm_pq(const Params& p, int l) {
     pg8::TileOrder S; S.nN = 8; S.total = 80 * 8; S.A = (const char*)p.hbuf; S.B = (const char*)p.wt_pq[l]; S.tA = (size_t)256 * 1024 * 2; S.tB = (size_t)256 * 1024 * 2;
     EpiStoreBf16 E; E.O = p.qp; E.ldc = 2048;
     pg8::gemm_phase<EpiStoreBf16, pg8::TileOrder, true, true>((LAS unsigned char*)smem, 1024, 1024, 1024, S, E);
     asm volatile("s_waitcnt vmcnt(0)" ::: "memory");
     __syncthreads();
+    if (gridDim.x == 256 && blockIdx.x < 128 && tidx() == 0)
+        __hip_atomic_store(p.bar + XB_STEAL + l * 128 + blockIdx.x, 1u + xb_xcc_id(), __ATOMIC_RELAXED, __HIP_MEMORY_SCOPE_AGENT);
     st_peer_topk(p, l);
 }
 
@@ -1140,11 +1347,11 @@
 #define GT_WAVE_LDS 12288
 #define FP4X(dw, b) __builtin_amdgcn_cvt_scalef32_pk_f32_fp4(dw, 1.0f, b)
 #define FP4B(dw, b) __builtin_amdgcn_cvt_scalef32_pk_bf16_fp4(dw, 1.0f, b)
-__device__ void st_peer_gather(const Params& p, int l) {
+__device__ __forceinline__ void st_peer_gather(const Params& p, int l) {
     const int lane = tidx() & 63, wid = __builtin_amdgcn_readfirstlane(tidx() >> 6), g = lane >> 3, pc = lane & 7;
     const u8_t* U = p.u8[l]; const u8_t* V = p.v8[l]; const float* SU = p.su[l]; const float* SV = p.sv[l];
     const bool b0 = (lane & 1) != 0, b1 = (lane & 2) != 0, b2 = (lane & 4) != 0, b3 = (lane & 8) != 0;
-    const int stride = gridDim.x * NWV, Tfirst = blockIdx.x * NWV + wid;
+    const int stride = gridDim.x * NWV, Tfirst = FAST_GROUPS() ? (int)(blockIdx.x & 7) * 256 + (int)(blockIdx.x >> 3) * NWV + wid : (int)blockIdx.x * NWV + wid;
     const int ka = 16 * g + pc, kb = ka + 8;
     LAS unsigned* eo_l = (LAS unsigned*)(smem + wid * GT_WAVE_LDS);
     LAS float* zw_l = (LAS float*)(smem + wid * GT_WAVE_LDS + GT_TPW * 512);
@@ -1156,10 +1363,12 @@
     for (int bb = 0; bb < 4; ++bb) selb[bb] = (0x0C0C0C0Cu & ~(0xFFu << (8 * (lane & 3)))) | ((unsigned)bb << (8 * (lane & 3)));
 #pragma unroll 1
     for (int Tr = Tfirst; Tr < T_TOK; Tr += stride * GT_TPW) {
-#pragma unroll
-        for (int k = 0; k < GT_TPW; ++k) {
-            const int T = Tr + k * stride;
-            if (T < T_TOK) { const int2 e = *(const int2*)(p.eidx + (size_t)T * 128 + 2 * lane); *(LAS u32x2*)(eo_l + k * 128 + 2 * lane) = (u32x2){(unsigned)e.x * 512u, (unsigned)e.y * 512u}; }
+        {
+            int2 ev[GT_TPW];
+#pragma unroll
+            for (int k = 0; k < GT_TPW; ++k) ev[k] = *(const int2*)(p.eidx + (size_t)min(Tr + k * stride, T_TOK - 1) * 128 + 2 * lane);
+#pragma unroll
+            for (int k = 0; k < GT_TPW; ++k) *(LAS u32x2*)(eo_l + k * 128 + 2 * lane) = (u32x2){(unsigned)ev[k].x * 512u, (unsigned)ev[k].y * 512u};
         }
         __builtin_amdgcn_wave_barrier();
 #pragma unroll 1
@@ -1248,26 +1457,63 @@
         __builtin_amdgcn_wave_barrier();
     }
     asm volatile("s_waitcnt vmcnt(0)" ::: "memory");
+    __syncthreads();
+    const int base_b = Tfirst - wid, ntb = (T_TOK - base_b + stride - 1) / stride;
+    int cur_mi = -1; float gtv[16], gsc[16], shv[16];
+    const int cb = lane * 16, tlast = wid * ntb + ntb - 1;
+    uint4 pm0, pm1, px0, px1;
+    { const int T0 = min(base_b + ((wid * ntb) & 7) + ((wid * ntb) >> 3) * stride, T_TOK - 1);
+      const uint4* op = (const uint4*)(p.mix + (size_t)T0 * 1024 + cb); const uint4* xp = (const uint4*)(p.xres + (size_t)T0 * 1024 + cb);
+      pm0 = op[0]; pm1 = op[1]; px0 = xp[0]; px1 = xp[1]; }
 #pragma unroll 1
-    for (int T = Tfirst; T < T_TOK; T += stride) {
+    for (int t = wid * ntb; t <= tlast; ++t) {
+        const int T = base_b + (t & 7) + (t >> 3) * stride;
+        const uint4 cm0 = pm0, cm1 = pm1, cx0 = px0, cx1 = px1;
+        { const int tn = min(t + 1, tlast), Tn = min(base_b + (tn & 7) + (tn >> 3) * stride, T_TOK - 1);
+          const uint4* op = (const uint4*)(p.mix + (size_t)Tn * 1024 + cb); const uint4* xp = (const uint4*)(p.xres + (size_t)Tn * 1024 + cb);
+          pm0 = op[0]; pm1 = op[1]; px0 = xp[0]; px1 = xp[1]; }
+        if (T >= T_TOK) continue;
         const TokInfo ti = tokinfo(T);
-        const int cb = lane * 16;
+        if (ti.mi != cur_mi) {
+            cur_mi = ti.mi;
+            { const uint4* gp = (const uint4*)(modvb(p, l, ti.mi, 5) + cb); float t8[8]; unpack8(gp[0], t8);
+#pragma unroll
+              for (int j = 0; j < 8; ++j) gtv[j] = t8[j];
+              unpack8(gp[1], t8);
+#pragma unroll
+              for (int j = 0; j < 8; ++j) gtv[8 + j] = t8[j]; }
+            if (l == 0) { const uint4* sp = (const uint4*)(modvb(p, 1, ti.mi, 0) + cb); const uint4* qp = (const uint4*)(modvb(p, 1, ti.mi, 1) + cb); float t8[8];
+              unpack8(sp[0], t8);
+#pragma unroll
+              for (int j = 0; j < 8; ++j) shv[j] = t8[j];
+              unpack8(sp[1], t8);
+#pragma unroll
+              for (int j = 0; j < 8; ++j) shv[8 + j] = t8[j];
+              unpack8(qp[0], t8);
+#pragma unroll
+              for (int j = 0; j < 8; ++j) gsc[j] = t8[j];
+              unpack8(qp[1], t8);
+#pragma unroll
+              for (int j = 0; j < 8; ++j) gsc[8 + j] = t8[j]; }
+            else { const float* gg = p.g_final + cb;
+#pragma unroll
+              for (int j = 0; j < 16; ++j) { gsc[j] = gg[j]; shv[j] = 0.f; } }
+        }
         float o16[16];
-        { const uint4* op = (const uint4*)(p.mix + (size_t)T * 1024 + cb); float t8[8]; unpack8(op[0], t8);
+        { float t8[8]; unpack8(cm0, t8);
 #pragma unroll
           for (int j = 0; j < 8; ++j) o16[j] = t8[j];
-          unpack8(op[1], t8);
+          unpack8(cm1, t8);
 #pragma unroll
           for (int j = 0; j < 8; ++j) o16[8 + j] = t8[j]; }
         bf16_t* xr = p.xres + (size_t)T * 1024 + cb;
-        const float* gt = modv(p, l, ti.mi, 5) + cb;
         float xn[16]; float ss = 0.f;
-        { const uint4* xp = (const uint4*)xr; float t8[8]; unpack8(xp[0], t8);
-#pragma unroll
-          for (int j = 0; j < 8; ++j) xn[j] = t8[j] + gt[j] * o16[j];
-          unpack8(xp[1], t8);
-#pragma unroll
-          for (int j = 0; j < 8; ++j) xn[8 + j] = t8[j] + gt[8 + j] * o16[8 + j]; }
+        { float t8[8]; unpack8(cx0, t8);
+#pragma unroll
+          for (int j = 0; j < 8; ++j) xn[j] = t8[j] + gtv[j] * o16[j];
+          unpack8(cx1, t8);
+#pragma unroll
+          for (int j = 0; j < 8; ++j) xn[8 + j] = t8[j] + gtv[8 + j] * o16[8 + j]; }
 #pragma unroll
         for (int j = 0; j < 16; ++j) ss += xn[j] * xn[j];
         ss = wave_sum(ss);
@@ -1277,22 +1523,20 @@
             for (int j = 0; j < 1; ++j) { uint4* xw = (uint4*)xr;
                 xw[0] = make_uint4(pack_bf16(xn[0], xn[1]), pack_bf16(xn[2], xn[3]), pack_bf16(xn[4], xn[5]), pack_bf16(xn[6], xn[7]));
                 xw[1] = make_uint4(pack_bf16(xn[8], xn[9]), pack_bf16(xn[10], xn[11]), pack_bf16(xn[12], xn[13]), pack_bf16(xn[14], xn[15])); }
-            const float* sh = modv(p, 1, ti.mi, 0) + cb; const float* sc = modv(p, 1, ti.mi, 1) + cb; const float* gg = p.g_mix[1] + cb;
             unsigned w[8];
 #pragma unroll
-            for (int j = 0; j < 8; ++j) w[j] = pack_bf16(xn[2 * j] * rstd * gg[2 * j] * (1.f + sc[2 * j]) + sh[2 * j], xn[2 * j + 1] * rstd * gg[2 * j + 1] * (1.f + sc[2 * j + 1]) + sh[2 * j + 1]);
+            for (int j = 0; j < 8; ++j) w[j] = pack_bf16(xn[2 * j] * rstd * gsc[2 * j] + shv[2 * j], xn[2 * j + 1] * rstd * gsc[2 * j + 1] + shv[2 * j + 1]);
             uint4* dd = (uint4*)(p.h3 + (size_t)T * 1024 + cb);
             dd[0] = make_uint4(w[0], w[1], w[2], w[3]); dd[1] = make_uint4(w[4], w[5], w[6], w[7]);
         } else {
-            const float* gg = p.g_final + cb;
             float* y = p.out + (size_t)T * 1024 + cb;
 #pragma unroll
-            for (int j = 0; j < 4; ++j) *(float4*)(y + 4 * j) = make_float4(xn[4 * j] * rstd * gg[4 * j], xn[4 * j + 1] * rstd * gg[4 * j + 1], xn[4 * j + 2] * rstd * gg[4 * j + 2], xn[4 * j + 3] * rstd * gg[4 * j + 3]);
-        }
-    }
-}
-
-__device__ void st_gemm_pool(const Params& p) {
+            for (int j = 0; j < 4; ++j) *(float4*)(y + 4 * j) = make_float4(xn[4 * j] * rstd * gsc[4 * j], xn[4 * j + 1] * rstd * gsc[4 * j + 1], xn[4 * j + 2] * rstd * gsc[4 * j + 2], xn[4 * j + 3] * rstd * gsc[4 * j + 3]);
+        }
+    }
+}
+
+__device__ __forceinline__ void st_gemm_pool(const Params& p) {
     struct OrderPool {
         const char* A; const char* B;
         __device__ __forceinline__ bool next(int i, pg8::Unit& u) const {
@@ -1337,16 +1581,25 @@
     wtab_init();
     __syncthreads();
     XcdBarrier b = xcd_barrier_post(p.bar, st);
+    if (threadIdx.x == 0) atomicOr(&p.bar[XB_GMASK + (blockIdx.x & 7)], 1u << xb_xcc_id());
     if (p.bar == nullptr) grid.sync();
 #ifndef REP_MASK
 #define REP_MASK 0
 #endif
 #define MK_ST(k) run_stage(p, k); if ((REP_MASK >> (k)) & 1) { xcd_barrier(b); run_stage(p, k); } if ((k) != 17) xcd_barrier(b);
-    MK_ST(0) MK_ST(1) MK_ST(2) MK_ST(3) run_stage(p, 4); MK_ST(18) MK_ST(5) MK_ST(6) MK_ST(7) MK_ST(8) MK_ST(9) MK_ST(11) MK_ST(13) MK_ST(14) MK_ST(15) MK_ST(17)
+#define MK_STL(k) run_stage(p, k); if (FAST_GROUPS()) grp_barrier(p.bar); else xcd_barrier(b);
+    MK_ST(0)
+    if (tidx() == 0) {
+        unsigned ok = (gridDim.x == 256u) ? 1u : 0u;
+        for (int g8 = 0; g8 < 8; ++g8) { const unsigned mk = xb_ld(&p.bar[XB_GMASK + g8]); if (mk == 0u || (mk & (mk - 1u)) != 0u) ok = 0u; }
+        st[2] = ok;
+    }
+    __syncthreads();
+    MK_STL(1) MK_ST(2) MK_ST(3) run_stage(p, 4); MK_ST(18) MK_ST(5) MK_STL(6) MK_STL(7) MK_STL(8) MK_STL(9) MK_STL(11) MK_ST(13) MK_STL(14) MK_STL(15) MK_ST(17)
 }
 
 extern "C" void kernel_launch(void* const* d_in, const int* in_sizes, int n_in, void* d_out, int out_size, void* d_ws, size_t ws_size, hipStream_t stream) {
-    constexpr size_t kDynLds = 131072 + 512;
+    constexpr size_t kDynLds = 131072 + 512 + 16384;
     static int grid_blocks = 0;
     if (!grid_blocks) {
         int dev = 0, cus = 0, per_cu = 0;
@@ -1373,7 +1626,7 @@
     auto take = [&](size_t bytes) { char* r = base + off; off += (bytes + 255) & ~(size_t)255; return r; };
     const size_t MiB = 1u << 20;
     p.bar = (unsigned*)take(16384);
-    p.mod = (float*)take((size_t)2 * 9 * 6144 * 4);
+    p.mod = (float*)take((size_t)2 * 9 * 6144 * 4); p.modb = (bf16_t*)take((size_t)2 * 9 * 6144 * 2);
     p.ropetab = (float*)take(3072 * 4); p.spl = (float*)take(1024 * 4);
     p.wt_in = (bf16_t*)take((size_t)NW_IN * 2); p.wt_uq = (bf16_t*)take((size_t)NW_UQ * 2); p.wt_ukv = (bf16_t*)take((size_t)NW_UKV * 2);
     p.wt_gate = (bf16_t*)take((size_t)NW_GATE * 2); p.wt_o = (bf16_t*)take((size_t)NW_O * 2); p.wt_pool = (bf16_t*)take((size_t)NW_POOL * 2);
@@ -1383,7 +1636,7 @@
     char* regX = take(80 * MiB);
     char* regQ = take(80 * MiB);
     char* regH = take(40 * MiB);
-    p.P = (bf16_t*)regX; p.a = (float*)regX; p.a1m = (bf16_t*)regX; p.xres = (bf16_t*)regX;
+    p.P = (bf16_t*)regX; p.a = (float*)regX; p.a1m = (bf16_t*)regX; p.abx = (unsigned*)regX; p.xres = (bf16_t*)regX;
     p.bxb = (bf16_t*)regQ; p.q = (bf16_t*)(regQ + 40 * MiB); p.agg = (float*)(regQ + 70 * MiB); p.qp = (bf16_t*)regQ; p.h3 = (bf16_t*)regQ;
     p.hbuf = (bf16_t*)regH;
     p.cqn = (bf16_t*)take((size_t)T_TOK * 384 * 2); p.ckvk = (bf16_t*)take((size_t)R_KEYS * 256 * 2); p.kropek = (bf16_t*)take((size_t)R_KEYS * 64 * 2);
```

Result: faster. 1.366 ms (-13.7%).
